# Kernel optimization log

Hardware: AMD Instinct MI355X
Metric: run time of the kernel (lower is better)

Reference implementation:

```python
"""One inference step (DEPTH layers) of a hybrid recurrent decoder trunk: RG-LRU branch and gated-DeltaNet branch run in parallel on the same sandwich-normalised input, each branch widened with a SiLU gate path, projected to D_MODEL, merged by per-channel sigmoid gates from the input, then one output projection.

Inputs:
  x_prompt        (BATCH, SEQ, D_MODEL)        new sequences, positions 0..SEQ-1
  x_sample        (DEC_BATCH, DEC_SEQ, D_MODEL) new tokens at positions PAST_LEN..PAST_LEN+DEC_SEQ-1
  state_lru_conv  (DEPTH, DEC_BATCH, CONV_W-1, LRU_WIDTH)   last 3 pre-conv RG-LRU inputs
  state_lru_h     (DEPTH, DEC_BATCH, LRU_WIDTH)             RG-LRU hidden state
  state_gdn_conv  (DEPTH, DEC_BATCH, CONV_W-1, GDN_QKV_W)   last 3 pre-conv q|k|v rows
  state_gdn_S     (DEPTH, DEC_BATCH, GDN_HEADS, GDN_DK, GDN_DV) delta-rule state matrices
  weights (leading DEPTH axis)
Outputs (tuple):
  y_prompt (BATCH, SEQ, D_MODEL), y_sample (DEC_BATCH, DEC_SEQ, D_MODEL),
  prompt states:  lru_conv (DEPTH,BATCH,3,LRU_WIDTH), lru_h (DEPTH,BATCH,LRU_WIDTH),
                  gdn_conv (DEPTH,BATCH,3,GDN_QKV_W), gdn_S (DEPTH,BATCH,GDN_HEADS,GDN_DK,GDN_DV)
  sample states:  same four arrays with leading dims (DEPTH, DEC_BATCH, ...)
"""
import jax, jax.numpy as jnp
from jax import lax
import numpy as np

D_MODEL = 1024
BATCH = 8
SEQ = 2048
DEPTH = 1
DEC_BATCH = 128
DEC_SEQ = 8
PAST_LEN = 16384

CONV_W = 4
LRU_WIDTH = D_MODEL
LRU_BLOCKS = 8
LRU_BLOCK = LRU_WIDTH // LRU_BLOCKS
LRU_C = 8.0
GDN_HEADS = 8
GDN_DK = 128
GDN_DV = 128
GDN_KEY_W = GDN_HEADS * GDN_DK
GDN_VAL_W = GDN_HEADS * GDN_DV
GDN_QKV_W = 2 * GDN_KEY_W + GDN_VAL_W
GDN_CHUNK = 64
NORM_EPS = 1e-6
IN_SPLITS = (LRU_WIDTH, LRU_WIDTH, GDN_QKV_W, GDN_VAL_W, GDN_HEADS, GDN_HEADS, D_MODEL, D_MODEL)
IN_WIDTH = sum(IN_SPLITS)


def rms_norm(x, gain):
    x32 = x.astype(jnp.float32)
    y = x32 * lax.rsqrt(jnp.mean(x32 * x32, axis=-1, keepdims=True) + NORM_EPS)
    return (y * gain.astype(jnp.float32)).astype(x.dtype)


def l2_normalize(x):
    return x * lax.rsqrt(jnp.sum(x * x, axis=-1, keepdims=True) + NORM_EPS)


def causal_depthwise_conv(x, buf, w):
    T = x.shape[1]
    xp = jnp.concatenate([buf.astype(x.dtype), x], axis=1)
    y = sum(xp[:, i:i + T] * w[i].astype(x.dtype) for i in range(CONV_W))
    return y, xp[:, xp.shape[1] - (CONV_W - 1):]


def rg_lru(xc, h0, reset, wa, ba, wx, bx, a_logit):
    B, T, _ = xc.shape
    x32 = xc.astype(jnp.float32)
    xb = x32.reshape(B, T, LRU_BLOCKS, LRU_BLOCK)
    r = jax.nn.sigmoid(jnp.einsum('btgi,gij->btgj', xb, wa.astype(jnp.float32)).reshape(B, T, LRU_WIDTH) + ba.astype(jnp.float32))
    ig = jax.nn.sigmoid(jnp.einsum('btgi,gij->btgj', xb, wx.astype(jnp.float32)).reshape(B, T, LRU_WIDTH) + bx.astype(jnp.float32))
    log_a = LRU_C * r * jax.nn.log_sigmoid(a_logit.astype(jnp.float32))
    rs = reset[None, :, None]
    a = jnp.where(rs, 0.0, jnp.exp(log_a))
    mult = jnp.where(rs, 1.0, jnp.sqrt(-jnp.expm1(2.0 * log_a)))
    b = mult * ig * x32
    b = b.at[:, 0].add(a[:, 0] * h0)

    def combine(left, right):
        al, bl = left
        ar, br = right
        return al * ar, ar * bl + br

    _, h = lax.associative_scan(combine, (a, b), axis=1)
    return h, h[:, -1]


def gated_delta_rule_chunked(q, k, v, g, beta, S0):
    B, T, H, DK = q.shape
    DV = v.shape[-1]
    C = min(GDN_CHUNK, T)
    n = -(-T // C)
    pad = n * C - T
    if pad:
        def padf(a):
            return jnp.pad(a, [(0, 0), (0, pad)] + [(0, 0)] * (a.ndim - 2))
        q, k, v, g, beta = padf(q), padf(k), padf(v), padf(g), padf(beta)

    def chunks(a):
        a = a.reshape((B, n, C, H) + a.shape[3:])
        return jnp.moveaxis(a, (1, 3), (0, 2))

    qc, kc, vc, bc = chunks(q), chunks(k), chunks(v), chunks(beta)
    gc = jnp.cumsum(chunks(g), axis=-1)
    idx = jnp.arange(C)
    causal = idx[:, None] >= idx[None, :]
    strict = idx[:, None] > idx[None, :]
    diff = gc[..., :, None] - gc[..., None, :]
    decay = jnp.where(causal, jnp.exp(jnp.where(causal, diff, 0.0)), 0.0)
    kb = kc * bc[..., None]
    M = jnp.where(strict, jnp.einsum('nbhik,nbhjk->nbhij', kb, kc) * decay, 0.0)
    P = -M
    Tinv = jnp.broadcast_to(jnp.eye(C, dtype=M.dtype), M.shape)
    for _ in range((C - 1).bit_length()):
        Tinv = Tinv + jnp.einsum('nbhij,nbhjk->nbhik', Tinv, P)
        P = jnp.einsum('nbhij,nbhjk->nbhik', P, P)
    u = jnp.einsum('nbhij,nbhjv->nbhiv', Tinv, vc * bc[..., None])
    w = jnp.einsum('nbhij,nbhjk->nbhik', Tinv, kb * jnp.exp(gc)[..., None])
    a_qk = jnp.where(causal, jnp.einsum('nbhik,nbhjk->nbhij', qc, kc) * decay, 0.0)
    q_dec = qc * jnp.exp(gc)[..., None]
    g_last = gc[..., -1]
    k_dec = kc * jnp.exp(g_last[..., None] - gc)[..., None]

    def step(S, xs):
        q_i, k_i, u_i, w_i, a_i, gl_i = xs
        v_new = u_i - jnp.einsum('bhck,bhkv->bhcv', w_i, S)
        o_i = jnp.einsum('bhck,bhkv->bhcv', q_i, S) + jnp.einsum('bhij,bhjv->bhiv', a_i, v_new)
        S = S * jnp.exp(gl_i)[..., None, None] + jnp.einsum('bhck,bhcv->bhkv', k_i, v_new)
        return S, o_i

    S_final, o = lax.scan(step, S0, (q_dec, k_dec, u, w, a_qk, g_last))
    o = jnp.moveaxis(o, (0, 2), (1, 3)).reshape(B, n * C, H, DV)[:, :T]
    return o, S_final


def hybrid_layer(x, lru_conv_buf, lru_h0, gdn_conv_buf, gdn_S0, start_pos,
                 norm_pre, norm_post, w_in, lru_conv_w, lru_conv_b, lru_wa, lru_ba, lru_wx, lru_bx,
                 lru_a_logit, gdn_conv_w, gdn_A_log, gdn_dt_bias, gdn_norm_w, w_br_lru, w_br_gdn, w_out):
    B, T, _ = x.shape
    u = rms_norm(x, norm_pre)
    z = jnp.einsum('btd,de->bte', u, w_in)
    offsets = np.cumsum(IN_SPLITS)[:-1].tolist()
    lru_x, lru_gate, gdn_qkv, gdn_gate, gdn_b, gdn_a, m_lru, m_gdn = jnp.split(z, offsets, axis=-1)

    lru_xc, lru_conv_new = causal_depthwise_conv(lru_x, lru_conv_buf, lru_conv_w)
    lru_xc = lru_xc + lru_conv_b.astype(x.dtype)
    reset = (jnp.arange(T) + start_pos) == 0
    h, lru_h_new = rg_lru(lru_xc, lru_h0.astype(jnp.float32), reset, lru_wa, lru_ba, lru_wx, lru_bx, lru_a_logit)
    lru_out = h.astype(x.dtype) * jax.nn.silu(lru_gate)

    qkv, gdn_conv_new = causal_depthwise_conv(gdn_qkv, gdn_conv_buf, gdn_conv_w)
    qkv = jax.nn.silu(qkv).astype(jnp.float32)
    q, k, v = jnp.split(qkv, [GDN_KEY_W, 2 * GDN_KEY_W], axis=-1)
    q = l2_normalize(q.reshape(B, T, GDN_HEADS, GDN_DK)) * (GDN_DK ** -0.5)
    k = l2_normalize(k.reshape(B, T, GDN_HEADS, GDN_DK))
    v = v.reshape(B, T, GDN_HEADS, GDN_DV)
    beta = jax.nn.sigmoid(gdn_b.astype(jnp.float32))
    g = -jnp.exp(gdn_A_log.astype(jnp.float32)) * jax.nn.softplus(gdn_a.astype(jnp.float32) + gdn_dt_bias.astype(jnp.float32))
    o, S_new = gated_delta_rule_chunked(q, k, v, g, beta, gdn_S0.astype(jnp.float32))
    o = o * lax.rsqrt(jnp.mean(o * o, axis=-1, keepdims=True) + NORM_EPS) * gdn_norm_w.astype(jnp.float32)
    o = o * jax.nn.silu(gdn_gate.astype(jnp.float32).reshape(B, T, GDN_HEADS, GDN_DV))
    gdn_out = o.reshape(B, T, GDN_VAL_W).astype(x.dtype)

    p_lru = jnp.einsum('bte,ed->btd', lru_out, w_br_lru)
    p_gdn = jnp.einsum('bte,ed->btd', gdn_out, w_br_gdn)
    merged = jax.nn.sigmoid(m_lru) * p_lru + jax.nn.sigmoid(m_gdn) * p_gdn
    y = jnp.einsum('btd,de->bte', merged, w_out)
    x_new = x + rms_norm(y, norm_post)
    return x_new, lru_conv_new, lru_h_new, gdn_conv_new, S_new


def setup_inputs(seed: int = 0) -> dict:
    key = jax.random.key(seed)
    ks = jax.random.split(key, 24)
    f32 = jnp.float32
    nrm = lambda k, shape, s: jax.random.normal(k, shape, f32) * s
    a_u = jax.random.uniform(ks[14], (DEPTH, LRU_WIDTH), f32, 0.9, 0.999)
    dt = jnp.exp(jax.random.uniform(ks[17], (DEPTH, GDN_HEADS), f32, np.log(0.001), np.log(0.1)))
    return {
        "x_prompt": nrm(ks[0], (BATCH, SEQ, D_MODEL), 1.0),
        "x_sample": nrm(ks[1], (DEC_BATCH, DEC_SEQ, D_MODEL), 1.0),
        "state_lru_conv": nrm(ks[2], (DEPTH, DEC_BATCH, CONV_W - 1, LRU_WIDTH), 1.0),
        "state_lru_h": nrm(ks[3], (DEPTH, DEC_BATCH, LRU_WIDTH), 0.5),
        "state_gdn_conv": nrm(ks[4], (DEPTH, DEC_BATCH, CONV_W - 1, GDN_QKV_W), 1.0),
        "state_gdn_S": nrm(ks[5], (DEPTH, DEC_BATCH, GDN_HEADS, GDN_DK, GDN_DV), 0.1),
        "norm_pre": 1.0 + nrm(ks[6], (DEPTH, D_MODEL), 0.05),
        "norm_post": 1.0 + nrm(ks[7], (DEPTH, D_MODEL), 0.05),
        "w_in": nrm(ks[8], (DEPTH, D_MODEL, IN_WIDTH), D_MODEL ** -0.5),
        "lru_conv_w": nrm(ks[9], (DEPTH, CONV_W, LRU_WIDTH), CONV_W ** -0.5),
        "lru_conv_b": nrm(ks[10], (DEPTH, LRU_WIDTH), 0.02),
        "lru_wa": nrm(ks[11], (DEPTH, LRU_BLOCKS, LRU_BLOCK, LRU_BLOCK), LRU_BLOCK ** -0.5),
        "lru_ba": nrm(ks[12], (DEPTH, LRU_WIDTH), 0.02),
        "lru_wx": nrm(ks[13], (DEPTH, LRU_BLOCKS, LRU_BLOCK, LRU_BLOCK), LRU_BLOCK ** -0.5),
        "lru_bx": nrm(ks[15], (DEPTH, LRU_WIDTH), 0.02),
        "lru_a_logit": jnp.log(a_u) - jnp.log1p(-a_u),
        "gdn_conv_w": nrm(ks[16], (DEPTH, CONV_W, GDN_QKV_W), CONV_W ** -0.5),
        "gdn_A_log": jnp.log(jax.random.uniform(ks[18], (DEPTH, GDN_HEADS), f32, 1.0, 16.0)),
        "gdn_dt_bias": dt + jnp.log(-jnp.expm1(-dt)),
        "gdn_norm_w": 1.0 + nrm(ks[19], (DEPTH, GDN_DV), 0.05),
        "w_br_lru": nrm(ks[20], (DEPTH, LRU_WIDTH, D_MODEL), LRU_WIDTH ** -0.5),
        "w_br_gdn": nrm(ks[21], (DEPTH, GDN_VAL_W, D_MODEL), GDN_VAL_W ** -0.5),
        "w_out": nrm(ks[22], (DEPTH, D_MODEL, D_MODEL), D_MODEL ** -0.5),
    }


def reference(x_prompt, x_sample, state_lru_conv, state_lru_h, state_gdn_conv, state_gdn_S,
              norm_pre, norm_post, w_in, lru_conv_w, lru_conv_b, lru_wa, lru_ba, lru_wx, lru_bx,
              lru_a_logit, gdn_conv_w, gdn_A_log, gdn_dt_bias, gdn_norm_w, w_br_lru, w_br_gdn, w_out):
    yp, ys = x_prompt, x_sample
    B = x_prompt.shape[0]
    p_lc, p_lh, p_gc, p_gs = [], [], [], []
    s_lc, s_lh, s_gc, s_gs = [], [], [], []
    for l in range(DEPTH):
        w_l = (norm_pre[l], norm_post[l], w_in[l], lru_conv_w[l], lru_conv_b[l], lru_wa[l], lru_ba[l],
               lru_wx[l], lru_bx[l], lru_a_logit[l], gdn_conv_w[l], gdn_A_log[l], gdn_dt_bias[l],
               gdn_norm_w[l], w_br_lru[l], w_br_gdn[l], w_out[l])
        yp, lc, lh, gc, gs = hybrid_layer(
            yp,
            jnp.zeros((B, CONV_W - 1, LRU_WIDTH), x_prompt.dtype),
            jnp.zeros((B, LRU_WIDTH), jnp.float32),
            jnp.zeros((B, CONV_W - 1, GDN_QKV_W), x_prompt.dtype),
            jnp.zeros((B, GDN_HEADS, GDN_DK, GDN_DV), jnp.float32),
            0, *w_l)
        p_lc.append(lc.astype(state_lru_conv.dtype))
        p_lh.append(lh.astype(state_lru_h.dtype))
        p_gc.append(gc.astype(state_gdn_conv.dtype))
        p_gs.append(gs.astype(state_gdn_S.dtype))
        ys, lc, lh, gc, gs = hybrid_layer(
            ys, state_lru_conv[l], state_lru_h[l], state_gdn_conv[l], state_gdn_S[l], PAST_LEN, *w_l)
        s_lc.append(lc.astype(state_lru_conv.dtype))
        s_lh.append(lh.astype(state_lru_h.dtype))
        s_gc.append(gc.astype(state_gdn_conv.dtype))
        s_gs.append(gs.astype(state_gdn_S.dtype))
    return (yp, ys,
            jnp.stack(p_lc), jnp.stack(p_lh), jnp.stack(p_gc), jnp.stack(p_gs),
            jnp.stack(s_lc), jnp.stack(s_lh), jnp.stack(s_gc), jnp.stack(s_gs))
```

## Files before the change

### kernel.hip

```cpp
#include <hip/hip_runtime.h>
#include <hip/hip_cooperative_groups.h>
#include <cstdio>
#include <cstdint>
namespace cg = cooperative_groups;

#define LAS __attribute__((address_space(3)))
typedef unsigned short bf16_t;
typedef short bf16x8 __attribute__((ext_vector_type(8)));
typedef short s16x4 __attribute__((ext_vector_type(4)));
typedef float f32x4 __attribute__((ext_vector_type(4)));
typedef unsigned u32x4 __attribute__((ext_vector_type(4)));
typedef unsigned u32x2 __attribute__((ext_vector_type(2)));

constexpr int DM = 1024, NROWS = 17408, NPROMPT = 16384, SEQ = 2048;
constexpr int ZW = 4096;
constexpr float EPS = 1e-6f;
constexpr size_t O_Y = 0, O_PLC = 17825792, O_PLH = 17850368, O_PGC = 17858560, O_PGS = 17932288,
                 O_SLC = 18980864, O_SLH = 19374080, O_SGC = 19505152, O_SGS = 20684800;
constexpr size_t MiB = 1u << 20;
constexpr size_t WS_W1T = 0, WS_W2T = 8 * MiB, WS_WBL = 16 * MiB, WS_WBG = 18 * MiB, WS_WO = 20 * MiB, WS_WA = 22 * MiB, WS_WX = 22 * MiB + 262144,
                 WS_BG = 23 * MiB, WS_GC = 25 * MiB, WS_HALO = 26 * MiB, WS_TINV = 31 * MiB, WS_AQK = 48 * MiB, WS_U = 65 * MiB, WS_Z1 = 99 * MiB, WS_BAR = 235 * MiB, WS_END = 236 * MiB;
constexpr int LDS_BYTES = 147456;

struct Args { const float* in[23]; float* out; unsigned char* ws; int ph_lo, ph_hi, flags, pad; };

typedef float f32x2_t __attribute__((ext_vector_type(2)));
typedef __bf16 bf16x2_t __attribute__((ext_vector_type(2)));
__device__ __forceinline__ unsigned cvt_pk_bf16(float lo, float hi) { f32x2_t v = {lo, hi}; bf16x2_t b = __builtin_convertvector(v, bf16x2_t); return __builtin_bit_cast(unsigned, b); }
__device__ __forceinline__ unsigned cvt_pk_bf16_asm(float lo, float hi) { unsigned r; asm volatile("v_cvt_pk_bf16_f32 %0, %1, %2" : "=v"(r) : "v"(lo), "v"(hi)); return r; }
__device__ __forceinline__ float bflo(unsigned w) { return __uint_as_float(w << 16); }
__device__ __forceinline__ float bfhi(unsigned w) { return __uint_as_float(w & 0xffff0000u); }
__device__ __forceinline__ float bf1(bf16_t b) { return __uint_as_float((unsigned)b << 16); }
__device__ __forceinline__ bf16_t f2bf(float f) { return (bf16_t)(cvt_pk_bf16(f, 0.f) & 0xffffu); }
__device__ __forceinline__ float sigmoidf_(float x) { return __builtin_amdgcn_rcpf(1.f + __expf(-x)); }
__device__ __forceinline__ float siluf_(float x) { return x * sigmoidf_(x); }
template <int CTRL> __device__ __forceinline__ float dpp_mov(float v) { return __int_as_float(__builtin_amdgcn_update_dpp(0, __float_as_int(v), CTRL, 0xF, 0xF, true)); }
__device__ __forceinline__ float row16_sum(float v) { v += dpp_mov<0xB1>(v); v += dpp_mov<0x4E>(v); v += dpp_mov<0x141>(v); v += dpp_mov<0x140>(v); return v; }
__device__ __forceinline__ float wave_sum(float v) {
    v = row16_sum(v);
    v += __shfl_xor(v, 16); v += __shfl_xor(v, 32);
    return v;
}
__device__ __forceinline__ void unpack8(const u32x4 w, float* f) {
    f[0] = bflo(w.x); f[1] = bfhi(w.x); f[2] = bflo(w.y); f[3] = bfhi(w.y); f[4] = bflo(w.z); f[5] = bfhi(w.z); f[6] = bflo(w.w); f[7] = bfhi(w.w);
}
__device__ __forceinline__ u32x4 pack8(const float* f) {
    u32x4 w; w.x = cvt_pk_bf16(f[0], f[1]); w.y = cvt_pk_bf16(f[2], f[3]); w.z = cvt_pk_bf16(f[4], f[5]); w.w = cvt_pk_bf16(f[6], f[7]); return w;
}
__device__ __forceinline__ bf16x8 pack_frag(const f32x4 a, const f32x4 b) {
    u32x4 w; w.x = cvt_pk_bf16(a[0], a[1]); w.y = cvt_pk_bf16(a[2], a[3]); w.z = cvt_pk_bf16(b[0], b[1]); w.w = cvt_pk_bf16(b[2], b[3]);
    return __builtin_bit_cast(bf16x8, w);
}
__device__ __forceinline__ bf16x8 lda_perm(const LAS bf16_t* rowp, int s, int fq, bool second) {
    if (second) return *(const LAS bf16x8*)(rowp + 32 * s + 8 * fq);
    const u32x2 lo = *(const LAS u32x2*)(rowp + 32 * s + 8 * fq);
    u32x4 w; w.x = lo.x; w.y = lo.y; w.z = 0u; w.w = 0u; return __builtin_bit_cast(bf16x8, w);
}
__device__ __forceinline__ void st_perm(LAS bf16_t* rowp, int ch, const u32x4 v) {
    const int c4 = ch & 3, f = 32 * (ch >> 2) + (c4 & 1) * 16 + (c4 >> 1) * 4;
    *(LAS u32x2*)(rowp + f) = (u32x2){v.x, v.y};
    *(LAS u32x2*)(rowp + f + 8) = (u32x2){v.z, v.w};
}
__device__ __forceinline__ s16x4 lds_tr(const LAS bf16_t* p) { return __builtin_bit_cast(s16x4, __builtin_amdgcn_ds_read_tr16_b64_v4i16((LAS s16x4*)p)); }

namespace pg8 {
constexpr int BM = 256, BK = 64, HALF = 128, HTB = HALF * BK * 2, STAGE_BYTES = 8 * HTB, NXCD = 8, WGM = 8;
__host__ __device__ __forceinline__ int lds_byte(int r, int c) { const int st = (r >> 4) * 2 + (c >> 5), rr = r & 15, cc = c & 31, ob = rr * 64 + cc * 2; return st * 1024 + (ob ^ (((ob >> 9) & 1) << 5)); }
__host__ __device__ __forceinline__ void stage_rc(int b, int& R, int& C) { const int st = b / 1024, sb = b % 1024, swz = sb ^ (((sb >> 9) & 1) << 5); R = (st >> 1) * 16 + swz / 64; C = (st & 1) * 32 + (swz % 64) / 2; }
__host__ __device__ __forceinline__ int perm32(int rho) { const int n = rho >> 4, i = rho & 15; return 8 * (i >> 2) + 4 * n + (i & 3); }
struct Unit { int pm, pn; };
struct Gemm { const bf16_t* A; const bf16_t* Bt; int M, N, K, lda; };
struct StaticOrder {
    int nM, nN, nwg, G, c;
    __device__ void init(int M, int N, int G_, int c_) { nM = M / BM; nN = N / BM; nwg = nM * nN; G = G_; c = c_; }
    __device__ bool next(int i, Unit& u) const {
        const long L = (long)i * G + c; if (L >= nwg) return false;
        int wgid = (int)L; { const int q = nwg / NXCD, r = nwg % NXCD, xcd = wgid % NXCD, off = wgid / NXCD; wgid = (xcd < r ? xcd * (q + 1) : r * (q + 1) + (xcd - r) * q) + off; }
        const int nig = WGM * nN, gid = wgid / nig, fm = gid * WGM, gsz = (nM - fm) < WGM ? (nM - fm) : WGM;
        u.pm = fm + ((wgid % nig) % gsz); u.pn = (wgid % nig) / gsz; return true;
    }
};
template <int MODE> struct Epi {
    static constexpr bool PERM = true;
    bf16_t* Z1; bf16_t* HALO; float* out;
    __device__ __forceinline__ void operator()(const f32x4 (&acc)[2][2][4][2], const Unit& u, int wr, int wc, int fr, int fq) const {
        const int col0 = u.pn * BM + wc * 32 + 8 * fq;
        if constexpr (MODE == 0 || MODE == 4 || MODE == 5) {
#pragma unroll
        for (int ai = 0; ai < 2; ++ai)
#pragma unroll
            for (int m = 0; m < 4; ++m) {
                const int row = u.pm * BM + ai * HALF + wr * 64 + m * 16 + fr;
                if constexpr (MODE == 0) {
                    bf16_t* rowp = Z1 + (size_t)row * ZW + col0;
                    const bool is_halo = (m == 3) && (fr >= 13) && (row < NPROMPT) && (u.pn >= 4);
                    int cs = -1; float* bl = nullptr; float* bg = nullptr;
                    if (row < NPROMPT) { const int t = row & (SEQ - 1); if (t >= SEQ - 3) { cs = t - (SEQ - 3); const int b = row >> 11; bl = out + O_PLC + (size_t)(b * 3 + cs) * 1024; bg = out + O_PGC + (size_t)(b * 3 + cs) * 3072; } }
                    else { const int t = row & 7; if (t >= 5) { cs = t - 5; const int s = (row - NPROMPT) >> 3; bl = out + O_SLC + (size_t)(s * 3 + cs) * 1024; bg = out + O_SGC + (size_t)(s * 3 + cs) * 3072; } }
#pragma unroll
                    for (int bj = 0; bj < 2; ++bj) {
                        const f32x4 v0 = acc[ai][bj][m][0], v1 = acc[ai][bj][m][1];
                        u32x4 w; w.x = cvt_pk_bf16(v0[0], v0[1]); w.y = cvt_pk_bf16(v0[2], v0[3]); w.z = cvt_pk_bf16(v1[0], v1[1]); w.w = cvt_pk_bf16(v1[2], v1[3]);
                        *(u32x4*)(rowp + bj * HALF) = w;
                        const int col = col0 + bj * HALF;
                        if (is_halo) *(u32x4*)(HALO + (size_t)((row >> 6) * 3 + (fr - 13)) * 3072 + (col - 1024)) = w;
                        if (cs >= 0) { float* d = (u.pn < 4) ? bl + col : bg + (col - 1024); *(f32x4*)d = v0; *(f32x4*)(d + 4) = v1; }
                    }
                } else if constexpr (MODE == 5) {
                    bf16_t* pp = (bf16_t*)out + (size_t)row * 2048 + col0;
#pragma unroll
                    for (int bj = 0; bj < 2; ++bj) {
                        const f32x4 v0 = acc[ai][bj][m][0], v1 = acc[ai][bj][m][1];
                        float o[8] = {v0[0], v0[1], v0[2], v0[3], v1[0], v1[1], v1[2], v1[3]};
#pragma unroll
                        for (int e = 0; e < 8; ++e) o[e] = sigmoidf_(o[e]);
                        *(u32x4*)(pp + bj * HALF) = pack8(o);
                    }
                } else {
                    float* rowp = out + (size_t)row * DM + col0;
#pragma unroll
                    for (int bj = 0; bj < 2; ++bj) { *(f32x4*)(rowp + bj * HALF) = acc[ai][bj][m][0]; *(f32x4*)(rowp + bj * HALF + 4) = acc[ai][bj][m][1]; }
                }
            }
        } else {
            const int cbase = (MODE == 1) ? col0 : 2048 + col0;
            const bool gate = (MODE == 1);
#pragma unroll
            for (int ai = 0; ai < 2; ++ai)
#pragma unroll
                for (int mh = 0; mh < 2; ++mh) {
                    u32x4 tv[2][2], sv[2][2];
#pragma unroll
                    for (int mm = 0; mm < 2; ++mm) {
                        const size_t rowi = (size_t)(u.pm * BM + ai * HALF + wr * 64 + (2 * mh + mm) * 16 + fr);
                        const bf16_t* rowp = Z1 + rowi * ZW + cbase;
                        const bf16_t* parkp = (const bf16_t*)out + rowi * 2048 + col0 + (MODE == 3 ? 1024 : 0);
#pragma unroll
                        for (int bj = 0; bj < 2; ++bj) {
                            if constexpr (MODE == 1) tv[mm][bj] = *(const u32x4*)(rowp + bj * HALF);
                            if constexpr (MODE == 2) tv[mm][bj] = *(const u32x4*)(parkp + bj * HALF);
                            if constexpr (MODE == 3) { tv[mm][bj] = *(const u32x4*)(rowp + bj * HALF); sv[mm][bj] = *(const u32x4*)(parkp + bj * HALF); }
                        }
                    }
#pragma unroll
                    for (int mm = 0; mm < 2; ++mm) {
                        const int m = 2 * mh + mm;
                        bf16_t* rowp = Z1 + (size_t)(u.pm * BM + ai * HALF + wr * 64 + m * 16 + fr) * ZW + cbase;
#pragma unroll
                        for (int bj = 0; bj < 2; ++bj) {
                            const f32x4 v0 = acc[ai][bj][m][0], v1 = acc[ai][bj][m][1];
                            float o[8] = {v0[0], v0[1], v0[2], v0[3], v1[0], v1[1], v1[2], v1[3]};
                            if constexpr (MODE == 1) {
                                if (gate) { float hf[8]; unpack8(tv[mm][bj], hf);
#pragma unroll
                                    for (int e = 0; e < 8; ++e) o[e] = siluf_(o[e]) * hf[e]; }
                                else {
#pragma unroll
                                    for (int e = 0; e < 8; ++e) o[e] = sigmoidf_(o[e]); }
                            } else if constexpr (MODE == 2) { float sf[8]; unpack8(tv[mm][bj], sf);
#pragma unroll
                                for (int e = 0; e < 8; ++e) o[e] *= sf[e];
                            } else { float tf[8], sf[8]; unpack8(tv[mm][bj], tf); unpack8(sv[mm][bj], sf);
#pragma unroll
                                for (int e = 0; e < 8; ++e) o[e] = tf[e] + sf[e] * o[e]; }
                            *(u32x4*)(rowp + bj * HALF) = pack8(o);
                        }
                    }
                }
        }
    }
};

struct SeqOrder {
    int base, step, n, smp;
    __device__ bool next(int i, Unit& u) const {
        if (i >= n) return false;
        const int t = base + i * step;
        if (smp) { u.pm = 64 + (t >> 2); u.pn = t & 3; }
        else { u.pm = (t & 7) * 8 + ((t >> 3) >> 2); u.pn = (t >> 3) & 3; }
        return true;
    }
};
template <class EpiT, class SchedT>
__device__ __forceinline__ void gemm_phase(LAS unsigned char* lds, const Gemm g, const SchedT& S, const EpiT& E) {
    const int tid = threadIdx.x, wid = __builtin_amdgcn_readfirstlane(tid >> 6), lane = tid & 63, wr = wid >> 2, wc = wid & 3, fr = lane & 15, fq = lane >> 4;
    const int K = g.K, nt = K / BK, lda = g.lda;
    unsigned voffA[2], voffB[2];
#pragma unroll
    for (int i = 0; i < 2; ++i) { int R, C; stage_rc(tid * 16 + i * 8192, R, C); const int Rb = EpiT::PERM ? ((R & ~31) + perm32(R & 31)) : R;
        voffA[i] = (unsigned)(R * lda + C) * 2u; voffB[i] = (unsigned)(Rb * K + C) * 2u; }
    const size_t kstep = (size_t)(BK * 2);
    const size_t hsA = (size_t)HALF * lda * 2, hsB = (size_t)HALF * K * 2;
    const size_t tsA = 2 * hsA, tsB = 2 * hsB;
    const unsigned ldsw = (unsigned)wid * 1024u;
    const int aoff = lds_byte(wr * 64 + fr, fq * 8), boff = lds_byte(wc * 32 + fr, fq * 8);
#define PG8_SA(b, h) (((b) * 2 + (h)) * HTB)
#define PG8_SB(b, h) ((4 + (b) * 2 + (h)) * HTB)
#define PG8_STAGE(bufoff, gbase, voff) do { _Pragma("unroll") for (int _i = 0; _i < 2; ++_i) \
        __builtin_amdgcn_global_load_lds((const unsigned*)((const char*)(gbase) + (voff)[_i]), (LAS unsigned*)(lds + (bufoff) + ldsw + _i * 8192), 16, 0, 0); } while (0)
#define PG8_LDA(dst, b, h) do { _Pragma("unroll") for (int m = 0; m < 4; ++m) _Pragma("unroll") for (int k = 0; k < 2; ++k) dst[m][k] = *(const LAS bf16x8*)(lds + PG8_SA(b, h) + aoff + m * 2048 + k * 1024); } while (0)
#define PG8_LDB(dst, b, h) do { _Pragma("unroll") for (int n = 0; n < 2; ++n) _Pragma("unroll") for (int k = 0; k < 2; ++k) dst[n][k] = *(const LAS bf16x8*)(lds + PG8_SB(b, h) + boff + n * 2048 + k * 1024); } while (0)
#define PG8_MMA(ai, bj, At, Bt) do { __builtin_amdgcn_s_setprio(1); _Pragma("unroll") for (int m = 0; m < 4; ++m) _Pragma("unroll") for (int n = 0; n < 2; ++n) _Pragma("unroll") for (int k = 0; k < 2; ++k) \
        acc[ai][bj][m][n] = __builtin_amdgcn_mfma_f32_16x16x32_bf16(Bt[n][k], At[m][k], acc[ai][bj][m][n], 0, 0, 0); __builtin_amdgcn_s_setprio(0); } while (0)
#define PG8_WAIT_V(n) asm volatile("s_waitcnt vmcnt(" #n ")" ::: "memory")
#define PG8_WAIT_L(n) asm volatile("s_waitcnt lgkmcnt(" #n ")" ::: "memory")
#define PG8_BAR __builtin_amdgcn_s_barrier()
#define PG8_SCHED __builtin_amdgcn_sched_barrier(0)
    Unit cur, nxt; int ui = 0;
    if (!S.next(0, cur)) return;
    f32x4 acc[2][2][4][2];
#pragma unroll
    for (int a = 0; a < 2; ++a)
#pragma unroll
        for (int b = 0; b < 2; ++b)
#pragma unroll
            for (int m = 0; m < 4; ++m)
#pragma unroll
                for (int n = 0; n < 2; ++n) acc[a][b][m][n] = (f32x4){0.f, 0.f, 0.f, 0.f};
    bf16x8 At[4][2], B0[2][2], B1[2][2];
    const char* cA = (const char*)g.A + (size_t)cur.pm * tsA; const char* cB = (const char*)g.Bt + (size_t)cur.pn * tsB;
    PG8_STAGE(PG8_SB(0, 0), cB, voffB); PG8_STAGE(PG8_SB(0, 1), cB + hsB, voffB); PG8_STAGE(PG8_SA(0, 0), cA, voffA); PG8_STAGE(PG8_SA(0, 1), cA + hsA, voffA);
    if (wr == 1) PG8_BAR;
    PG8_WAIT_V(2); PG8_BAR;
    PG8_STAGE(PG8_SB(1, 0), cB + kstep, voffB); PG8_STAGE(PG8_SA(1, 0), cA + kstep, voffA); PG8_STAGE(PG8_SB(1, 1), cB + hsB + kstep, voffB);
    PG8_WAIT_V(6); PG8_BAR;
    for (;;) {
        const bool has_next = S.next(ui + 1, nxt);
        const char* nA = has_next ? (const char*)g.A + (size_t)nxt.pm * tsA : cA; const char* nB = has_next ? (const char*)g.Bt + (size_t)nxt.pn * tsB : cB;
        for (int t = 0; t < nt; t += 2) {
            const bool last = (t == nt - 2);
            const char* a1 = cA + (size_t)(t + 1) * kstep;
            const char* a2 = last ? nA : cA + (size_t)(t + 2) * kstep; const char* b2 = last ? nB : cB + (size_t)(t + 2) * kstep;
            const char* a3 = a2 + kstep; const char* b3 = b2 + kstep;
            PG8_LDB(B0, 0, 0); PG8_LDB(B1, 0, 1); PG8_SCHED; PG8_LDA(At, 0, 0); PG8_STAGE(PG8_SA(1, 1), a1 + hsA, voffA);
            PG8_WAIT_V(8); PG8_WAIT_L(0); PG8_BAR; PG8_MMA(0, 0, At, B0); PG8_MMA(0, 1, At, B1); PG8_BAR; PG8_SCHED;
            PG8_LDA(At, 0, 1); PG8_STAGE(PG8_SB(0, 0), b2, voffB); PG8_STAGE(PG8_SB(0, 1), b2 + hsB, voffB); PG8_STAGE(PG8_SA(0, 0), a2, voffA);
            PG8_WAIT_V(8); PG8_WAIT_L(0); PG8_BAR; PG8_MMA(1, 0, At, B0); PG8_MMA(1, 1, At, B1); PG8_BAR; PG8_SCHED;
            PG8_LDB(B0, 1, 0); PG8_LDB(B1, 1, 1); PG8_SCHED; PG8_LDA(At, 1, 0); PG8_STAGE(PG8_SA(0, 1), a2 + hsA, voffA);
            PG8_WAIT_V(8); PG8_WAIT_L(0); PG8_BAR; PG8_MMA(0, 0, At, B0); PG8_MMA(0, 1, At, B1); PG8_BAR; PG8_SCHED;
            PG8_LDA(At, 1, 1); PG8_STAGE(PG8_SB(1, 0), b3, voffB); PG8_STAGE(PG8_SB(1, 1), b3 + hsB, voffB); PG8_STAGE(PG8_SA(1, 0), a3, voffA);
            PG8_WAIT_V(8); PG8_WAIT_L(0); PG8_BAR; PG8_MMA(1, 0, At, B0); PG8_MMA(1, 1, At, B1); PG8_BAR; PG8_SCHED;
        }
        if (wr == 0) PG8_BAR;
        E(acc, cur, wr, wc, fr, fq);
        if (!has_next) break;
#pragma unroll
        for (int a = 0; a < 2; ++a)
#pragma unroll
            for (int b = 0; b < 2; ++b)
#pragma unroll
                for (int m = 0; m < 4; ++m)
#pragma unroll
                    for (int n = 0; n < 2; ++n) acc[a][b][m][n] = (f32x4){0.f, 0.f, 0.f, 0.f};
        cur = nxt; cA = nA; cB = nB; ++ui;
        if (wr == 1) PG8_BAR;
    }
    PG8_WAIT_V(0);
    PG8_BAR;
#undef PG8_SA
#undef PG8_SB
#undef PG8_STAGE
#undef PG8_LDA
#undef PG8_LDB
#undef PG8_MMA
#undef PG8_WAIT_V
#undef PG8_WAIT_L
#undef PG8_BAR
#undef PG8_SCHED
}
}

__device__ __forceinline__ void transpose_item(const float* W, int ldw, int src_col, bf16_t* WTrow, int k0, int lane) {
#pragma unroll
    for (int hf = 0; hf < 2; ++hf) {
        float v[32];
#pragma unroll
        for (int kk = 0; kk < 32; ++kk) v[kk] = W[(size_t)(k0 + hf * 32 + kk) * ldw + src_col + lane];
#pragma unroll
        for (int q = 0; q < 4; ++q) { u32x4 w; w.x = cvt_pk_bf16_asm(v[8 * q], v[8 * q + 1]); w.y = cvt_pk_bf16_asm(v[8 * q + 2], v[8 * q + 3]); w.z = cvt_pk_bf16_asm(v[8 * q + 4], v[8 * q + 5]); w.w = cvt_pk_bf16_asm(v[8 * q + 6], v[8 * q + 7]);
            *(u32x4*)(WTrow + k0 + hf * 32 + 8 * q) = w; }
    }
}
__device__ __forceinline__ void p0_prologue(const Args& a, LAS unsigned char* L) {
    const int tid = threadIdx.x, lane = tid & 63, wave = tid >> 6;
    const int gw = blockIdx.x * 8 + wave, NGW = gridDim.x * 8;
    unsigned char* ws = a.ws;
    const float* w_in = a.in[8];
    for (int it = gw; it < 2880; it += NGW) {
        if (it < 2048) {
            const int which = it >> 10, r = it & 1023, nb = r >> 4, kb = r & 15, n0 = nb * 64;
            int src;
            if (which == 0) src = (n0 < 1024) ? n0 : n0 + 1024;
            else src = (n0 < 1024) ? 1024 + n0 : (n0 < 2048) ? 5120 + (n0 - 1024) : (n0 < 3072) ? 6160 + (n0 - 2048) : 7184 + (n0 - 3072);
            bf16_t* WT = (bf16_t*)(ws + (which ? WS_W2T : WS_W1T));
            transpose_item(w_in, 8208, src, WT + (size_t)(n0 + lane) * 1024, kb * 64, lane);
        } else if (it < 2816) {
            const int r = it - 2048, which = r >> 8, q = r & 255, nb = q >> 4, kb = q & 15;
            const float* W = which == 0 ? a.in[20] : which == 1 ? a.in[21] : a.in[22];
            bf16_t* WT = (bf16_t*)(ws + (which == 0 ? WS_WBL : which == 1 ? WS_WBG : WS_WO));
            transpose_item(W, 1024, nb * 64, WT + (size_t)(nb * 64 + lane) * 1024, kb * 64, lane);
        } else {
            const int r = it - 2816, which = r >> 5, q = r & 31, g = q >> 2, nb = (q >> 1) & 1, kb = q & 1;
            const float* W = (which == 0 ? a.in[11] : a.in[13]) + (size_t)g * 16384;
            bf16_t* WT = (bf16_t*)(ws + (which == 0 ? WS_WA : WS_WX)) + (size_t)g * 16384;
            transpose_item(W, 128, nb * 64, WT + (size_t)(nb * 64 + lane) * 128, kb * 64, lane);
        }
    }
    LAS float* wT = (LAS float*)L;
    for (int idx = tid; idx < 16384; idx += 512) { const int k = idx >> 4, c = idx & 15; wT[c * 1024 + k] = w_in[(size_t)k * 8208 + 6144 + c]; }
    __syncthreads();
    const float* x_p = a.in[0]; const float* x_s = a.in[1]; const float* gain = a.in[6];
    bf16_t* U = (bf16_t*)(ws + WS_U); float* BG = (float*)(ws + WS_BG);
    f32x4 gn[4];
#pragma unroll
    for (int j = 0; j < 4; ++j) gn[j] = ((const f32x4*)gain)[lane + 64 * j];
    for (int m = gw; m < NROWS; m += NGW) {
        const float* xr = (m < NPROMPT) ? x_p + (size_t)m * DM : x_s + (size_t)(m - NPROMPT) * DM;
        f32x4 v[4]; float s = 0.f;
#pragma unroll
        for (int j = 0; j < 4; ++j) { v[j] = ((const f32x4*)xr)[lane + 64 * j]; s += (v[j].x * v[j].x + v[j].y * v[j].y) + (v[j].z * v[j].z + v[j].w * v[j].w); }
        const float rs = rsqrtf(wave_sum(s) * (1.f / DM) + EPS);
#pragma unroll
        for (int j = 0; j < 4; ++j) { v[j] = v[j] * rs * gn[j];
            u32x2 o; o.x = cvt_pk_bf16(v[j].x, v[j].y); o.y = cvt_pk_bf16(v[j].z, v[j].w);
            ((u32x2*)(U + (size_t)m * DM))[lane + 64 * j] = o; }
        float mine = 0.f;
#pragma unroll 1
        for (int c0 = 0; c0 < 16; c0 += 4) {
            float p[4];
#pragma unroll
            for (int cc = 0; cc < 4; ++cc) {
                p[cc] = 0.f;
#pragma unroll
                for (int j = 0; j < 4; ++j) { const f32x4 w = ((const LAS f32x4*)(wT + (c0 + cc) * 1024))[lane + 64 * j]; p[cc] += (v[j].x * w.x + v[j].y * w.y) + (v[j].z * w.z + v[j].w * w.w); }
            }
#pragma unroll
            for (int cc = 0; cc < 4; ++cc) p[cc] = row16_sum(p[cc]);
#pragma unroll
            for (int cc = 0; cc < 4; ++cc) p[cc] += __shfl_xor(p[cc], 16);
#pragma unroll
            for (int cc = 0; cc < 4; ++cc) p[cc] += __shfl_xor(p[cc], 32);
#pragma unroll
            for (int cc = 0; cc < 4; ++cc) if (lane == c0 + cc) mine = p[cc];
        }
        if (lane < 8) BG[(size_t)m * 16 + lane] = 1.f / (1.f + expf(-mine));
        else if (lane < 16) { const int h = lane - 8; const float xx = mine + a.in[18][h]; const float sp = xx > 20.f ? xx : log1pf(expf(xx)); BG[(size_t)m * 16 + lane] = -expf(a.in[17][h]) * sp; }
    }
}

#ifndef DRY_SKIP
#define DRY_SKIP 0
#endif
__device__ __forceinline__ void p2_gdn_local(const Args& a, LAS unsigned char* L, const bool dry) {
    const int tid = threadIdx.x, lane = tid & 63, wave = __builtin_amdgcn_readfirstlane(tid >> 6), fr = lane & 15, fq = lane >> 4;
    LAS bf16_t* QS = (LAS bf16_t*)(L);
    LAS bf16_t* KS = (LAS bf16_t*)(L + 17408);
    LAS float* MS = (LAS float*)(L + 52224);
    LAS bf16_t* AS = (LAS bf16_t*)(L + 68864);
    LAS bf16_t* TS = (LAS bf16_t*)(L + 78080);
    LAS float* GCS = (LAS float*)(L + 87296);
    LAS float* BES = (LAS float*)(L + 87552);
    LAS bf16_t* RAW = (LAS bf16_t*)(L + 87808);
    LAS float* CW = (LAS float*)(L + 140336);
    LAS bf16_t* SH = (LAS bf16_t*)(L + 52224);
    bf16_t* Z1 = (bf16_t*)(a.ws + WS_Z1); const bf16_t* HALO = (const bf16_t*)(a.ws + WS_HALO);
    const float* BG = (const float*)(a.ws + WS_BG); float* GC = (float*)(a.ws + WS_GC);
    bf16_t* TINV = (bf16_t*)(a.ws + WS_TINV); bf16_t* AQK = (bf16_t*)(a.ws + WS_AQK);
    const float* st_gc = a.in[4]; const float* cw = a.in[16];
    u32x4 nr[7];
    int zo[7], lo[7];
#pragma unroll
    for (int k = 0; k < 7; ++k) {
        int q = tid + 512 * k; if (q > 3215) q = 3215;
        const int rr = q / 48, rem = q - rr * 48;
        zo[k] = (rr >= 3 ? rr - 3 : 0) * ZW + (rem >> 4) * 1024 + (rem & 15) * 8;
        lo[k] = rr * 392 + rem * 8;
    }
    const int rr0 = tid / 48;
    const int ho0 = rr0 * 3072 + ((tid - rr0 * 48) >> 4) * 1024 + ((tid - rr0 * 48) & 15) * 8;
    auto prefetch = [&](int u) {
        const int grp = u >> 3, h = u & 7; const bool smp = grp >= 256; const bool nohalo = smp || ((grp & 31) == 0);
        const bf16_t* zb = Z1 + (size_t)grp * 64 * ZW + 1024 + h * 128;
#pragma unroll
        for (int k = 0; k < 7; ++k) {
            const bf16_t* src = zb + zo[k];
            if (k == 0 && rr0 < 3 && !nohalo) src = HALO + (size_t)(grp - 1) * 3 * 3072 + h * 128 + ho0;
            u32x4 v = *(const u32x4*)src;
            if (k == 0 && rr0 < 3 && nohalo) v = (u32x4){0u, 0u, 0u, 0u};
            nr[k] = v;
        }
    };
    int hprev = -1;
    if ((int)blockIdx.x < 2176) prefetch(blockIdx.x);
    for (int u = blockIdx.x; u < 2176; u += gridDim.x) {
        const int grp = u >> 3, h = u & 7; const bool smp = grp >= 256; const int row0 = grp * 64;
        const int t = tid >> 3, p = tid & 7;
        __syncthreads();
#pragma unroll
        for (int k = 0; k < 7; ++k) {
            const int q = tid + 512 * k;
            if (q < 3216) *(LAS u32x4*)(RAW + lo[k]) = nr[k];
        }
        if (h != hprev) {
#pragma unroll
            for (int k = 0; k < 3; ++k) { const int idx = tid + 512 * k, i = idx / 384, c = idx - i * 384; CW[idx] = cw[(size_t)i * 3072 + (c >> 7) * 1024 + h * 128 + (c & 127)]; }
            hprev = h;
        }
        if (smp) {
            for (int idx = tid; idx < 9216; idx += 512) { const int sr = idx / 384, c = idx - sr * 384;
                SH[sr * 392 + c] = f2bf(st_gc[(size_t)((grp - 256) * 24 + sr) * 3072 + (c >> 7) * 1024 + h * 128 + (c & 127)]); }
        }
        if (tid < 64) {
            float g = BG[(size_t)(row0 + tid) * 16 + 8 + h]; const float be = BG[(size_t)(row0 + tid) * 16 + h];
            const int li = smp ? (tid & 7) : tid;
#pragma unroll
            for (int d = 1; d < 64; d <<= 1) { const float o = __shfl_up(g, d); if (li >= d) g += o; }
            GCS[tid] = g; BES[tid] = be; GC[(size_t)(row0 + tid) * 8 + h] = g;
        }
        __syncthreads();
        if (u + (int)gridDim.x < 2176) prefetch(u + gridDim.x);
#pragma unroll 1
        for (int seg = (dry && (DRY_SKIP & 4)) ? 3 : 0; seg < 3; ++seg) {
            float av[16];
#pragma unroll
            for (int e = 0; e < 16; ++e) av[e] = 0.f;
#pragma unroll
            for (int i = 0; i < 4; ++i) {
                const int ts8 = (t & 7) - 3 + i;
                const LAS bf16_t* rp = (smp && ts8 < 0) ? SH + ((t >> 3) * 3 + ts8 + 3) * 392 : RAW + (t + i) * 392;
                rp += seg * 128 + 16 * p;
                float xv[16];
                const u32x4 w0 = *(const LAS u32x4*)rp, w1 = *(const LAS u32x4*)(rp + 8); unpack8(w0, xv); unpack8(w1, xv + 8);
                const LAS float* wp = CW + i * 384 + seg * 128 + 16 * p;
#pragma unroll
                for (int q = 0; q < 4; ++q) { const f32x4 f = *(const LAS f32x4*)(wp + 4 * q); av[4 * q] += f.x * xv[4 * q]; av[4 * q + 1] += f.y * xv[4 * q + 1]; av[4 * q + 2] += f.z * xv[4 * q + 2]; av[4 * q + 3] += f.w * xv[4 * q + 3]; }
            }
            float ss = 0.f;
#pragma unroll
            for (int e = 0; e < 16; ++e) { av[e] = siluf_(av[e]); ss += av[e] * av[e]; }
            ss += __shfl_xor(ss, 1); ss += __shfl_xor(ss, 2); ss += __shfl_xor(ss, 4);
            const float rs = (seg == 2) ? 1.f : rsqrtf(ss + EPS) * (seg == 0 ? 0.08838834764831845f : 1.f);
#pragma unroll
            for (int e = 0; e < 16; ++e) av[e] *= rs;
            LAS bf16_t* d = QS + seg * 8704 + t * 136 + 16 * p;
            *(LAS u32x4*)d = pack8(av); *(LAS u32x4*)(d + 8) = pack8(av + 8);
        }
        __syncthreads();
        if (!dry)
#pragma unroll
        for (int q = 0; q < 6; ++q) {
            const int idx = tid + 512 * q, seg = idx >> 10, r = (idx >> 4) & 63, ch = idx & 15;
            *(u32x4*)(Z1 + (size_t)(row0 + r) * ZW + 1024 + seg * 1024 + h * 128 + ch * 8) = *(const LAS u32x4*)(QS + seg * 8704 + r * 136 + ch * 8);
        }
        if (!(dry && (DRY_SKIP & 2)))
        {
            const int sel = wave >> 2, ti = wave & 3;
            const LAS bf16_t* XA = sel ? QS : KS;
            bf16x8 af[4], bfr[4][4]; float gi[4], bi[4], gj[4];
#pragma unroll
            for (int ks = 0; ks < 4; ++ks) af[ks] = *(const LAS bf16x8*)(XA + (16 * ti + fr) * 136 + 32 * ks + 8 * fq);
#pragma unroll
            for (int tj = 0; tj < 4; ++tj) {
                gj[tj] = GCS[16 * tj + fr];
#pragma unroll
                for (int ks = 0; ks < 4; ++ks) bfr[tj][ks] = *(const LAS bf16x8*)(KS + (16 * tj + fr) * 136 + 32 * ks + 8 * fq);
            }
#pragma unroll
            for (int r = 0; r < 4; ++r) { gi[r] = GCS[16 * ti + 4 * fq + r]; bi[r] = BES[16 * ti + 4 * fq + r]; }
            __builtin_amdgcn_sched_barrier(0);
            f32x4 acc[4];
#pragma unroll
            for (int tj = 0; tj < 4; ++tj) {
                acc[tj] = (f32x4){0.f, 0.f, 0.f, 0.f};
                if (tj <= ti) {
#pragma unroll
                    for (int ks = 0; ks < 4; ++ks) acc[tj] = __builtin_amdgcn_mfma_f32_16x16x32_bf16(af[ks], bfr[tj][ks], acc[tj], 0, 0, 0);
                }
            }
            float ov[4][4];
#pragma unroll
            for (int tj = 0; tj < 4; ++tj)
#pragma unroll
                for (int r = 0; r < 4; ++r) {
                    const int i = 16 * ti + 4 * fq + r, j = 16 * tj + fr;
                    const bool same = smp ? ((i >> 3) == (j >> 3)) : true;
                    const float e = __expf(fminf(gi[r] - gj[tj], 0.f));
                    const bool keep = same && (sel == 0 ? (i > j) : (i >= j));
                    ov[tj][r] = keep ? (sel == 0 ? bi[r] : 1.f) * acc[tj][r] * e : 0.f;
                }
            if (sel == 0) {
#pragma unroll
                for (int tj = 0; tj < 4; ++tj)
#pragma unroll
                    for (int r = 0; r < 4; ++r) MS[(16 * ti + 4 * fq + r) * 65 + 16 * tj + fr] = ov[tj][r];
            } else {
#pragma unroll
                for (int tj = 0; tj < 4; ++tj)
#pragma unroll
                    for (int r = 0; r < 4; ++r) AS[(16 * ti + 4 * fq + r) * 72 + 16 * tj + fr] = f2bf(ov[tj][r]);
            }
        }
        __syncthreads();
        if (!(dry && (DRY_SKIP & 1)))
        {
            float mrow[64];
#pragma unroll
            for (int j = 0; j < 64; ++j) mrow[j] = MS[lane * 65 + j];
            float X[8];
#pragma unroll
            for (int cc = 0; cc < 8; ++cc) X[cc] = (lane == 8 * cc + wave) ? 1.f : 0.f;
#pragma unroll
            for (int j = 0; j < 64; ++j) {
                float sv[8];
#pragma unroll
                for (int cc = 0; cc < 8; ++cc) sv[cc] = (8 * cc <= j) ? __uint_as_float(__builtin_amdgcn_readlane(__float_as_uint(X[cc]), j)) : 0.f;
                const float nm = -mrow[j];
#pragma unroll
                for (int cc = 0; cc < 8; ++cc) if (8 * cc <= j) X[cc] = fmaf(nm, sv[cc], X[cc]);
            }
#pragma unroll
            for (int cc = 0; cc < 8; ++cc) TS[lane * 72 + 8 * cc + wave] = f2bf(X[cc]);
        }
        __syncthreads();
        {
            const int r = tid >> 3, ch = tid & 7;
            const size_t o = ((size_t)u * 64 + r) * 64 + ch * 8;
            *(u32x4*)(TINV + o) = *(const LAS u32x4*)(TS + r * 72 + ch * 8);
            *(u32x4*)(AQK + o) = *(const LAS u32x4*)(AS + r * 72 + ch * 8);
        }
    }
    __syncthreads();
}

__device__ __forceinline__ u32x4 gdn_norm8(const u32x4 o8, const LAS float* part8, const LAS float* nw8) {
    const f32x4 p0 = *(const LAS f32x4*)part8, p1 = *(const LAS f32x4*)(part8 + 4);
    const float tot = ((p0[0] + p0[1]) + (p0[2] + p0[3])) + ((p1[0] + p1[1]) + (p1[2] + p1[3]));
    const float rs = rsqrtf(tot * (1.f / 128.f) + EPS);
    float f[8]; unpack8(o8, f);
#pragma unroll
    for (int e = 0; e < 8; ++e) f[e] = f[e] * rs * nw8[e];
    return pack8(f);
}

template <int MT>
__device__ __forceinline__ void gdn_scan_unit(const Args& a, LAS unsigned char* L, int sq, int h, const bool dry) {
    constexpr bool SMP = (MT == 1);
    constexpr int NR = MT * 16, NS2 = (MT + 1) / 2, NV = SMP ? 8 : 64;
    constexpr int BUFB = 71168;
    const int tid = threadIdx.x, lane = tid & 63, wave = __builtin_amdgcn_readfirstlane(tid >> 6), fr = lane & 15, fq = lane >> 4;
    LAS float* OSS = (LAS float*)(L + 2 * BUFB);
    bf16_t* Z1 = (bf16_t*)(a.ws + WS_Z1);
    const float* BG = (const float*)(a.ws + WS_BG); const float* GC = (const float*)(a.ws + WS_GC);
    const bf16_t* TINV = (const bf16_t*)(a.ws + WS_TINV); const bf16_t* AQK = (const bf16_t*)(a.ws + WS_AQK);
    const int dv = 16 * wave + fr;
    LAS float* NWS = (LAS float*)(L + 2 * BUFB + 2048);
    if (tid < 128) NWS[tid] = a.in[19][tid];
    const LAS float* nw8 = NWS + (tid & 15) * 8;
    f32x4 S[8];
    if (SMP) {
        const float* S0 = a.in[5] + (size_t)(sq * 8 + h) * 16384;
#pragma unroll
        for (int dt = 0; dt < 8; ++dt)
#pragma unroll
            for (int r = 0; r < 4; ++r) S[dt][r] = S0[(size_t)(16 * dt + 4 * fq + r) * 128 + dv];
    } else {
#pragma unroll
        for (int dt = 0; dt < 8; ++dt) S[dt] = (f32x4){0.f, 0.f, 0.f, 0.f};
    }
    const int nch = SMP ? 1 : 32;
    const int o8 = SMP ? (sq & 7) * 8 : 0;
    u32x4 pk[6], pt[2]; float pg = 0.f, pb = 0.f;
    auto load_chunk = [&](int c) {
        const int rowc = SMP ? NPROMPT + sq * 8 : sq * SEQ + 64 * c;
        const int grp = SMP ? 256 + (sq >> 3) : (sq * 32 + c);
#pragma unroll
        for (int q = 0; q < 2; ++q) {
            const int idx = tid + 512 * q, r = idx >> 4, ch = idx & 15;
            const bool ok = SMP ? ((idx < NR * 16) && (r < NV)) : true;
            const int rcl = ok ? r : 0;
#pragma unroll
            for (int seg = 0; seg < 3; ++seg) {
                u32x4 v = *(const u32x4*)(Z1 + (size_t)(rowc + rcl) * ZW + 1024 + seg * 1024 + h * 128 + ch * 8);
                if (!ok) v = (u32x4){0u, 0u, 0u, 0u};
                pk[q * 3 + seg] = v;
            }
        }
        {
            const int r = tid >> 3, ch = tid & 7;
            bool ok; size_t o;
            if (SMP) { ok = (r < 8) && (ch == 0); o = ((size_t)(grp * 8 + h) * 64 + o8 + (ok ? r : 0)) * 64 + o8; }
            else { ok = true; o = ((size_t)(grp * 8 + h) * 64 + r) * 64 + ch * 8; }
            u32x4 v0 = *(const u32x4*)(TINV + o), v1 = *(const u32x4*)(AQK + o);
            if (!ok) { v0 = (u32x4){0u, 0u, 0u, 0u}; v1 = v0; }
            pt[0] = v0; pt[1] = v1;
        }
        if (tid < 64) { const bool ok = tid < NV; const int tc = ok ? tid : 0; pg = GC[(size_t)(rowc + tc) * 8 + h]; pb = BG[(size_t)(rowc + tc) * 16 + h]; if (!ok) { pg = 0.f; pb = 0.f; } }
    };
    auto write_chunk = [&](LAS unsigned char* B) {
        LAS bf16_t* KSb = (LAS bf16_t*)(B); LAS bf16_t* QSb = (LAS bf16_t*)(B + 17408); LAS bf16_t* VSb = (LAS bf16_t*)(B + 34816);
        LAS bf16_t* TSb = (LAS bf16_t*)(B + 52224); LAS bf16_t* ASb = (LAS bf16_t*)(B + 61440);
#pragma unroll
        for (int q = 0; q < 2; ++q) {
            const int idx = tid + 512 * q, r = idx >> 4, ch = idx & 15;
            if (idx < NR * 16) {
                st_perm(QSb + r * 136, ch, pk[q * 3 + 0]);
                st_perm(KSb + r * 136, ch, pk[q * 3 + 1]);
                *(LAS u32x4*)(VSb + r * 136 + ch * 8) = pk[q * 3 + 2];
            }
        }
        { const int r = tid >> 3, ch = tid & 7; if (r < NR) { st_perm(TSb + r * 72, ch, pt[0]); st_perm(ASb + r * 72, ch, pt[1]); } }
        if (tid < 64) { ((LAS float*)(B + 70656))[tid] = pg; ((LAS float*)(B + 70912))[tid] = pb; }
    };
    load_chunk(0);
    write_chunk(L);
    if (nch > 1) load_chunk(1);
#define SB_ __builtin_amdgcn_sched_barrier(0)
    for (int c = 0; c < nch; ++c) {
        const int rowc = SMP ? NPROMPT + sq * 8 : sq * SEQ + 64 * c;
        LAS unsigned char* B = L + (c & 1) * BUFB;
        LAS unsigned char* Bo = L + ((c & 1) ^ 1) * BUFB;
        LAS bf16_t* KS = (LAS bf16_t*)(B); LAS bf16_t* QS = (LAS bf16_t*)(B + 17408); LAS bf16_t* VS = (LAS bf16_t*)(B + 34816);
        LAS bf16_t* TS = (LAS bf16_t*)(B + 52224); LAS bf16_t* AS = (LAS bf16_t*)(B + 61440);
        LAS float* GCS = (LAS float*)(B + 70656); LAS float* BES = (LAS float*)(B + 70912);
        __syncthreads();
        if (c > 0 && !dry) {
            const LAS bf16_t* OSo = (const LAS bf16_t*)(Bo + 17408);
#pragma unroll
            for (int q = 0; q < 2; ++q) {
                const int idx = tid + 512 * q, r = idx >> 4, ch = idx & 15;
                *(u32x4*)(Z1 + (size_t)(rowc - 64 + r) * ZW + 1024 + h * 128 + ch * 8) = gdn_norm8(*(const LAS u32x4*)(OSo + r * 136 + ch * 8), OSS + r * 8, nw8);
            }
        }

        const float gl = GCS[NV - 1];
        bf16x8 Sb[4];
#pragma unroll
        for (int s = 0; s < 4; ++s) Sb[s] = pack_frag(S[2 * s], S[2 * s + 1]);
        f32x4 R[MT], P[MT];
#pragma unroll
        for (int mt = 0; mt < MT; ++mt) {
            bf16x8 fk[4];
#pragma unroll
            for (int s = 0; s < 4; ++s) fk[s] = lda_perm(KS + (16 * mt + fr) * 136, s, fq, true);
            SB_;
            R[mt] = (f32x4){0.f, 0.f, 0.f, 0.f}; P[mt] = (f32x4){0.f, 0.f, 0.f, 0.f};
#pragma unroll
            for (int s = 0; s < 4; ++s) R[mt] = __builtin_amdgcn_mfma_f32_16x16x32_bf16(fk[s], Sb[s], R[mt], 0, 0, 0);
            SB_;
#pragma unroll
            for (int s = 0; s < 4; ++s) fk[s] = lda_perm(QS + (16 * mt + fr) * 136, s, fq, true);
            SB_;
#pragma unroll
            for (int s = 0; s < 4; ++s) P[mt] = __builtin_amdgcn_mfma_f32_16x16x32_bf16(fk[s], Sb[s], P[mt], 0, 0, 0);
            SB_;
        }
        __syncthreads();
        if (c + 1 < nch) write_chunk(Bo);
        SB_;
#pragma unroll
        for (int m0 = 0; m0 < MT; m0 += 2) {
            float gi_[2][4], vi_[2][4], bi_[2][4];
#pragma unroll
            for (int mm = 0; mm < 2; ++mm) if (m0 + mm < MT) {
#pragma unroll
                for (int r = 0; r < 4; ++r) { const int i = 16 * (m0 + mm) + 4 * fq + r; gi_[mm][r] = GCS[i]; bi_[mm][r] = BES[i]; vi_[mm][r] = bf1(VS[i * 136 + dv]); }
            }
            SB_;
#pragma unroll
            for (int mm = 0; mm < 2; ++mm) if (m0 + mm < MT) {
#pragma unroll
                for (int r = 0; r < 4; ++r) {
                    const float e = __expf(gi_[mm][r]);
                    R[m0 + mm][r] = bi_[mm][r] * (vi_[mm][r] - e * R[m0 + mm][r]);
                    P[m0 + mm][r] *= e;
                }
            }
            SB_;
        }
        bf16x8 rb[NS2];
#pragma unroll
        for (int s2 = 0; s2 < NS2; ++s2) rb[s2] = pack_frag(R[2 * s2], (2 * s2 + 1 < MT) ? R[(2 * s2 + 1 < MT) ? 2 * s2 + 1 : 0] : (f32x4){0.f, 0.f, 0.f, 0.f});
        f32x4 Vn[MT];
#pragma unroll
        for (int m0 = 0; m0 < MT; m0 += 2) {
            bf16x8 ft[2][NS2];
#pragma unroll
            for (int mm = 0; mm < 2; ++mm) if (m0 + mm < MT) {
#pragma unroll
                for (int s2 = 0; s2 < NS2; ++s2) ft[mm][s2] = lda_perm(TS + (16 * (m0 + mm) + fr) * 72, s2, fq, 2 * s2 + 1 < MT);
            }
            SB_;
#pragma unroll
            for (int mm = 0; mm < 2; ++mm) if (m0 + mm < MT) {
                Vn[m0 + mm] = (f32x4){0.f, 0.f, 0.f, 0.f};
#pragma unroll
                for (int s2 = 0; s2 < NS2; ++s2) Vn[m0 + mm] = __builtin_amdgcn_mfma_f32_16x16x32_bf16(ft[mm][s2], rb[s2], Vn[m0 + mm], 0, 0, 0);
            }
            SB_;
        }
        const int q4 = fr >> 2, p4 = fr & 3;
        bf16x8 fs[1][2][NS2];
        auto ld_tr = [&](int set, int dt) {
#pragma unroll
            for (int s2 = 0; s2 < NS2; ++s2) {
                const s16x4 lo = lds_tr(KS + (32 * s2 + 4 * fq + q4) * 136 + 32 * (dt >> 1) + 8 * p4 + 4 * (dt & 1));
                s16x4 hi = (s16x4){0, 0, 0, 0};
                if (2 * s2 + 1 < MT) hi = lds_tr(KS + (32 * s2 + 16 + 4 * fq + q4) * 136 + 32 * (dt >> 1) + 8 * p4 + 4 * (dt & 1));
                bf16x8 af; af[0] = lo[0]; af[1] = lo[1]; af[2] = lo[2]; af[3] = lo[3]; af[4] = hi[0]; af[5] = hi[1]; af[6] = hi[2]; af[7] = hi[3];
                fs[set][dt & 1][s2] = af;
            }
        };
        bf16x8 vb[NS2], vdb[NS2];
#pragma unroll
        for (int s2 = 0; s2 < NS2; ++s2) {
            const int m1 = (2 * s2 + 1 < MT) ? 2 * s2 + 1 : 0;
            const f32x4 z = (f32x4){0.f, 0.f, 0.f, 0.f};
            vb[s2] = pack_frag(Vn[2 * s2], (2 * s2 + 1 < MT) ? Vn[m1] : z);
            f32x4 d0, d1;
#pragma unroll
            for (int r = 0; r < 4; ++r) { d0[r] = Vn[2 * s2][r] * __expf(gl - GCS[32 * s2 + 4 * fq + r]); d1[r] = (2 * s2 + 1 < MT) ? Vn[m1][r] * __expf(gl - GCS[32 * s2 + 16 + 4 * fq + r]) : 0.f; }
            vdb[s2] = pack_frag(d0, d1);
        }
#pragma unroll
        for (int m0 = 0; m0 < MT; m0 += 2) {
            bf16x8 fa2[2][NS2];
#pragma unroll
            for (int mm = 0; mm < 2; ++mm) if (m0 + mm < MT) {
#pragma unroll
                for (int s2 = 0; s2 < NS2; ++s2) fa2[mm][s2] = lda_perm(AS + (16 * (m0 + mm) + fr) * 72, s2, fq, 2 * s2 + 1 < MT);
            }
            SB_;
#pragma unroll
            for (int mm = 0; mm < 2; ++mm) if (m0 + mm < MT) {
#pragma unroll
                for (int s2 = 0; s2 < NS2; ++s2) P[m0 + mm] = __builtin_amdgcn_mfma_f32_16x16x32_bf16(fa2[mm][s2], vb[s2], P[m0 + mm], 0, 0, 0);
            }
            SB_;
        }
        {
            const float eg = __expf(gl);
#pragma unroll
            for (int d0 = 0; d0 < 8; d0 += 2) {
                ld_tr(0, d0); ld_tr(0, d0 + 1);
                SB_;
#pragma unroll
                for (int dt = d0; dt < d0 + 2; ++dt) {
                    S[dt] = S[dt] * eg;
#pragma unroll
                    for (int s2 = 0; s2 < NS2; ++s2) S[dt] = __builtin_amdgcn_mfma_f32_16x16x32_bf16(fs[0][dt & 1][s2], vdb[s2], S[dt], 0, 0, 0);
                }
                SB_;
            }
        }
#pragma unroll
        for (int mt = 0; mt < MT; ++mt) {
            f32x4 qv;
#pragma unroll
            for (int r = 0; r < 4; ++r) { qv[r] = row16_sum(P[mt][r] * P[mt][r]); QS[(16 * mt + 4 * fq + r) * 136 + dv] = f2bf(P[mt][r]); }
            if (fr < 4) OSS[(16 * mt + 4 * fq + fr) * 8 + wave] = (fr == 0) ? qv[0] : (fr == 1) ? qv[1] : (fr == 2) ? qv[2] : qv[3];
        }
        if (c + 2 < nch) load_chunk(c + 2);
    }
#undef SB_
    __syncthreads();
    {
        const int rowl = SMP ? NPROMPT + sq * 8 : sq * SEQ + 64 * (nch - 1);
        const LAS bf16_t* OSl = (const LAS bf16_t*)(L + ((nch - 1) & 1) * BUFB + 17408);
#pragma unroll
        for (int q = 0; q < 2; ++q) {
            const int idx = tid + 512 * q, r = idx >> 4, ch = idx & 15;
            if (idx < NR * 16 && r < NV && !dry) *(u32x4*)(Z1 + (size_t)(rowl + r) * ZW + 1024 + h * 128 + ch * 8) = gdn_norm8(*(const LAS u32x4*)(OSl + r * 136 + ch * 8), OSS + r * 8, nw8);
        }
    }
    float* So = a.out + (SMP ? O_SGS : O_PGS) + (size_t)(sq * 8 + h) * 16384;
#pragma unroll
    for (int dt = 0; dt < 8; ++dt)
#pragma unroll
        for (int r = 0; r < 4; ++r) So[(size_t)(16 * dt + 4 * fq + r) * 128 + dv] = S[dt][r];
    __syncthreads();
}

__device__ __forceinline__ void lru_unit(const Args& a, LAS unsigned char* L, bool smp, int bidx, int g, const bool dry) {
    const int tid = threadIdx.x, lane = tid & 63, wave = __builtin_amdgcn_readfirstlane(tid >> 6), fr = lane & 15, fq = lane >> 4;
    LAS float* XC = (LAS float*)(L);
    LAS bf16_t* XB = (LAS bf16_t*)(L + 33792);
    LAS bf16_t* HS = (LAS bf16_t*)(L + 51200);
    LAS bf16_t* RW = (LAS bf16_t*)(L + 68608);
    LAS bf16_t* SH = (LAS bf16_t*)(L + 86832);
    LAS float* CWL = (LAS float*)(L + 93360);
    bf16_t* Z1 = (bf16_t*)(a.ws + WS_Z1);
    const bf16_t* WAT = (const bf16_t*)(a.ws + WS_WA) + (size_t)g * 16384;
    const bf16_t* WXT = (const bf16_t*)(a.ws + WS_WX) + (size_t)g * 16384;
    const float* cw = a.in[9]; const float* cb = a.in[10];
    const int c = 16 * wave + fr, col = g * 128 + c;
    const float ba = a.in[12][col], bx = a.in[14][col];
    const float al = a.in[15][col];
    const float ls = -(al > 0.f ? log1pf(expf(-al)) : (log1pf(expf(al)) - al));
    bf16x8 Bwa[4], Bwx[4];
#pragma unroll
    for (int ks = 0; ks < 4; ++ks) { Bwa[ks] = *(const bf16x8*)(WAT + (size_t)c * 128 + 32 * ks + 8 * fq); Bwx[ks] = *(const bf16x8*)(WXT + (size_t)c * 128 + 32 * ks + 8 * fq); }
    const int ntile = smp ? 1 : 32;
    float carry = 0.f;
    const int t = tid >> 3, p = tid & 7, cc0 = 16 * p, gc0 = g * 128 + cc0;
    for (int idx = tid; idx < 640; idx += 512) { const int i = idx >> 7, cc = idx & 127; CWL[idx] = (i < 4) ? cw[(size_t)i * 1024 + g * 128 + cc] : cb[g * 128 + cc]; }
    if (smp) { for (int idx = tid; idx < 3072; idx += 512) { const int sr = idx >> 7, cc = idx & 127; SH[sr * 136 + cc] = f2bf(a.in[2][(size_t)(bidx * 24 + sr) * 1024 + g * 128 + cc]); } }
    const int row00 = smp ? NPROMPT + bidx * 64 : bidx * SEQ;
    LAS bf16_t* RW2 = (LAS bf16_t*)(L + 95920);
    u32x4 nx0 = *(const u32x4*)(Z1 + (size_t)(row00 + t) * ZW + gc0), nx1 = *(const u32x4*)(Z1 + (size_t)(row00 + t) * ZW + gc0 + 8);
    u32x4 pv0 = (u32x4){0u, 0u, 0u, 0u}, pv1 = pv0;
    *(LAS u32x4*)(RW + (3 + t) * 136 + cc0) = nx0; *(LAS u32x4*)(RW + (3 + t) * 136 + cc0 + 8) = nx1;
    if (t >= 61) { *(LAS u32x4*)(RW + (t - 61) * 136 + cc0) = pv0; *(LAS u32x4*)(RW + (t - 61) * 136 + cc0 + 8) = pv1; }
    pv0 = nx0; pv1 = nx1;
    if (ntile > 1) { nx0 = *(const u32x4*)(Z1 + (size_t)(row00 + 64 + t) * ZW + gc0); nx1 = *(const u32x4*)(Z1 + (size_t)(row00 + 64 + t) * ZW + gc0 + 8); }
    for (int j = 0; j < ntile; ++j) {
        const int rowt = row00 + 64 * j;
        const LAS bf16_t* RWc = (j & 1) ? RW2 : RW;
        __syncthreads();
        {
            float y[16];
#pragma unroll
            for (int q = 0; q < 4; ++q) { const f32x4 f = *(const LAS f32x4*)(CWL + 512 + cc0 + 4 * q); y[4 * q] = f.x; y[4 * q + 1] = f.y; y[4 * q + 2] = f.z; y[4 * q + 3] = f.w; }
#pragma unroll
            for (int i = 0; i < 4; ++i) {
                const int ts8 = (t & 7) - 3 + i;
                const LAS bf16_t* rp = ((smp && ts8 < 0) ? SH + ((t >> 3) * 3 + ts8 + 3) * 136 : RWc + (t + i) * 136) + cc0;
                float xv[16];
                const u32x4 w0 = *(const LAS u32x4*)rp, w1 = *(const LAS u32x4*)(rp + 8); unpack8(w0, xv); unpack8(w1, xv + 8);
#pragma unroll
                for (int q = 0; q < 4; ++q) { const f32x4 f = *(const LAS f32x4*)(CWL + i * 128 + cc0 + 4 * q); y[4 * q] += f.x * xv[4 * q]; y[4 * q + 1] += f.y * xv[4 * q + 1]; y[4 * q + 2] += f.z * xv[4 * q + 2]; y[4 * q + 3] += f.w * xv[4 * q + 3]; }
            }
#pragma unroll
            for (int q = 0; q < 4; ++q) *(LAS f32x4*)(XC + t * 132 + cc0 + 4 * q) = (f32x4){y[4 * q], y[4 * q + 1], y[4 * q + 2], y[4 * q + 3]};
            *(LAS u32x4*)(XB + t * 136 + cc0) = pack8(y); *(LAS u32x4*)(XB + t * 136 + cc0 + 8) = pack8(y + 8);
        }
        if (j > 0 && !dry) {
#pragma unroll
            for (int q = 0; q < 2; ++q) {
                const int idx = tid + 512 * q, r = idx >> 4, ch = idx & 15;
                *(u32x4*)(Z1 + (size_t)(rowt - 64 + r) * ZW + g * 128 + ch * 8) = *(const LAS u32x4*)(HS + r * 136 + ch * 8);
            }
        }
        __syncthreads();
        f32x4 R[4], I[4];
#pragma unroll
        for (int mt = 0; mt < 4; ++mt) {
            bf16x8 fx[4];
#pragma unroll
            for (int ks = 0; ks < 4; ++ks) fx[ks] = *(const LAS bf16x8*)(XB + (16 * mt + fr) * 136 + 32 * ks + 8 * fq);
            __builtin_amdgcn_sched_barrier(0);
            R[mt] = (f32x4){0.f, 0.f, 0.f, 0.f}; I[mt] = (f32x4){0.f, 0.f, 0.f, 0.f};
#pragma unroll
            for (int ks = 0; ks < 4; ++ks) {
                R[mt] = __builtin_amdgcn_mfma_f32_16x16x32_bf16(fx[ks], Bwa[ks], R[mt], 0, 0, 0);
                I[mt] = __builtin_amdgcn_mfma_f32_16x16x32_bf16(fx[ks], Bwx[ks], I[mt], 0, 0, 0);
            }
            __builtin_amdgcn_sched_barrier(0);
        }
        float xc_[4][4];
#pragma unroll
        for (int mt = 0; mt < 4; ++mt)
#pragma unroll
            for (int r = 0; r < 4; ++r) xc_[mt][r] = XC[(16 * mt + 4 * fq + r) * 132 + c];
        __builtin_amdgcn_sched_barrier(0);
        float av[4][4], bv[4][4], Al[4], Bl[4];
#pragma unroll
        for (int mt = 0; mt < 4; ++mt) {
            Al[mt] = 1.f; Bl[mt] = 0.f;
#pragma unroll
            for (int r = 0; r < 4; ++r) {
                const int i = 16 * mt + 4 * fq + r;
                const float rr = sigmoidf_(R[mt][r] + ba);
                const float ig = sigmoidf_(I[mt][r] + bx);
                const float la = 8.f * rr * ls;
                float aa = __expf(la), mult = __builtin_amdgcn_sqrtf(fmaxf(fmaf(-aa, aa, 1.f), 0.f));
                if (!smp && j == 0 && i == 0) { aa = 0.f; mult = 1.f; }
                av[mt][r] = aa; bv[mt][r] = mult * ig * xc_[mt][r];
                Bl[mt] = aa * Bl[mt] + bv[mt][r]; Al[mt] *= aa;
            }
        }
        float Ag[4][4], Bg[4][4];
#pragma unroll
        for (int mt = 0; mt < 4; ++mt)
#pragma unroll
            for (int q = 0; q < 4; ++q) { Ag[mt][q] = __shfl(Al[mt], fr + 16 * q); Bg[mt][q] = __shfl(Bl[mt], fr + 16 * q); }
        float h0v[4] = {0.f, 0.f, 0.f, 0.f};
        if (smp) {
#pragma unroll
            for (int mt = 0; mt < 4; ++mt) h0v[mt] = a.in[3][(size_t)(bidx * 8 + 2 * mt + (fq >> 1)) * 1024 + col];
        }
#pragma unroll
        for (int mt = 0; mt < 4; ++mt) {
            float hin;
            if (smp) {
                hin = h0v[mt];
                const float A_ = (fq == 1) ? Ag[mt][0] : Ag[mt][2], B_ = (fq == 1) ? Bg[mt][0] : Bg[mt][2];
                hin = (fq & 1) ? A_ * hin + B_ : hin;
            } else {
                hin = carry;
#pragma unroll
                for (int q = 0; q < 3; ++q) hin = (q < fq) ? Ag[mt][q] * hin + Bg[mt][q] : hin;
#pragma unroll
                for (int q = 0; q < 4; ++q) carry = Ag[mt][q] * carry + Bg[mt][q];
            }
#pragma unroll
            for (int r = 0; r < 4; ++r) { hin = av[mt][r] * hin + bv[mt][r]; HS[(16 * mt + 4 * fq + r) * 136 + c] = f2bf(hin); }
            if (smp) { if (fq & 1) a.out[O_SLH + (size_t)(bidx * 8 + 2 * mt + (fq >> 1)) * 1024 + col] = hin; }
            else if (j == ntile - 1 && mt == 3 && fq == 3) a.out[O_PLH + (size_t)bidx * 1024 + col] = hin;
        }
        if (j + 1 < ntile) {
            LAS bf16_t* RWn = (j & 1) ? RW : RW2;
            *(LAS u32x4*)(RWn + (3 + t) * 136 + cc0) = nx0; *(LAS u32x4*)(RWn + (3 + t) * 136 + cc0 + 8) = nx1;
            if (t >= 61) { *(LAS u32x4*)(RWn + (t - 61) * 136 + cc0) = pv0; *(LAS u32x4*)(RWn + (t - 61) * 136 + cc0 + 8) = pv1; }
            pv0 = nx0; pv1 = nx1;
            if (j + 2 < ntile) { nx0 = *(const u32x4*)(Z1 + (size_t)(rowt + 128 + t) * ZW + gc0); nx1 = *(const u32x4*)(Z1 + (size_t)(rowt + 128 + t) * ZW + gc0 + 8); }
        }
    }
    __syncthreads();
    {
        const int rowl = row00 + 64 * (ntile - 1);
#pragma unroll
        for (int q = 0; q < 2; ++q) {
            const int idx = tid + 512 * q, r = idx >> 4, ch = idx & 15;
            if (!dry) *(u32x4*)(Z1 + (size_t)(rowl + r) * ZW + g * 128 + ch * 8) = *(const LAS u32x4*)(HS + r * 136 + ch * 8);
        }
    }
    __syncthreads();
}

#ifndef DRY3_SKIP
#define DRY3_SKIP 0
#endif
__device__ __forceinline__ void p3_scans(const Args& a, LAS unsigned char* L, const bool dry) {
    if (!(dry && (DRY3_SKIP & 1))) for (int u = blockIdx.x; u < 64; u += gridDim.x) gdn_scan_unit<4>(a, L, u >> 3, u & 7, dry);
    if (!(dry && (DRY3_SKIP & 2))) for (int u = blockIdx.x; u < 128; u += gridDim.x) if (u >= 64) lru_unit(a, L, false, (u - 64) >> 3, (u - 64) & 7, dry);
    if (gridDim.x >= 256) {
        const int nb = gridDim.x - 128, b = blockIdx.x - 128;
        if (b >= 0) {
            if (!(dry && (DRY3_SKIP & 8))) for (int u = b; u < 128; u += nb) lru_unit(a, L, true, u >> 3, u & 7, dry);
            if (!(dry && (DRY3_SKIP & 4))) for (int u = b; u < 1024; u += nb) gdn_scan_unit<1>(a, L, u >> 3, u & 7, dry);
            pg8::Gemm gm{(const bf16_t*)(a.ws + WS_U), (const bf16_t*)(a.ws + WS_W2T) + (size_t)2048 * 1024, NROWS, 1280, 1024, 1024};
            pg8::StaticOrder Sm; Sm.init(NROWS, 1280, nb, b);
            pg8::Epi<5> Em{nullptr, nullptr, a.out};
            pg8::gemm_phase(L, gm, Sm, Em);
        }
    } else {
        {
            pg8::Gemm gm{(const bf16_t*)(a.ws + WS_U), (const bf16_t*)(a.ws + WS_W2T) + (size_t)2048 * 1024, NROWS, 1280, 1024, 1024};
            pg8::StaticOrder Sm; Sm.init(NROWS, 1280, gridDim.x, blockIdx.x);
            pg8::Epi<5> Em{nullptr, nullptr, a.out};
            pg8::gemm_phase(L, gm, Sm, Em);
        }
        for (int u = blockIdx.x; u < 1152; u += gridDim.x) if (u >= 128) gdn_scan_unit<1>(a, L, (u - 128) >> 3, (u - 128) & 7, dry);
        for (int u = blockIdx.x; u < 1280; u += gridDim.x) if (u >= 1152) lru_unit(a, L, true, (u - 1152) >> 3, (u - 1152) & 7, dry);
    }
}

__device__ __forceinline__ void p7_final(const Args& a, const int row_lo, const int row_hi, const int wblk, const int nblk) {
    const int tid = threadIdx.x, lane = tid & 63, wave = tid >> 6;
    const int gw = row_lo + wblk * 8 + wave, NGW = nblk * 8;
    const float* gain = a.in[7];
    f32x4 gn[4];
#pragma unroll
    for (int j = 0; j < 4; ++j) gn[j] = ((const f32x4*)gain)[lane + 64 * j];
    for (int m = gw; m < row_hi; m += NGW) {
        const float* xr = (m < NPROMPT) ? a.in[0] + (size_t)m * DM : a.in[1] + (size_t)(m - NPROMPT) * DM;
        float* yr = a.out + (size_t)m * DM;
        f32x4 v[4]; float s = 0.f;
#pragma unroll
        for (int j = 0; j < 4; ++j) { v[j] = ((const f32x4*)yr)[lane + 64 * j]; s += (v[j].x * v[j].x + v[j].y * v[j].y) + (v[j].z * v[j].z + v[j].w * v[j].w); }
        const float rs = rsqrtf(wave_sum(s) * (1.f / DM) + EPS);
#pragma unroll
        for (int j = 0; j < 4; ++j) { const f32x4 x = ((const f32x4*)xr)[lane + 64 * j]; ((f32x4*)yr)[lane + 64 * j] = x + v[j] * rs * gn[j]; }
    }
}


#define XB_TMO      128
#define XB_XCNT(j)  (256  + 64 * (j))
#define XB_XSUB(j)  (1280 + 64 * (j))
#define XB_XGEN(j)  (2304 + 64 * (j))
#define XB_TOP      3328
#define XB_TOPGEN   3392
#define XCD_BAR_WORDS 3456
#define XB_SPIN_CAP (1u << 22)
__device__ __forceinline__ unsigned xb_ld(unsigned* p)              { return __hip_atomic_load(p, __ATOMIC_RELAXED, __HIP_MEMORY_SCOPE_AGENT); }
__device__ __forceinline__ unsigned xb_add(unsigned* p, unsigned v) { return __hip_atomic_fetch_add(p, v, __ATOMIC_RELAXED, __HIP_MEMORY_SCOPE_AGENT); }
__device__ __forceinline__ unsigned xb_xcc_id() { return (unsigned)__builtin_amdgcn_s_getreg((3 << 11) | 20) & 0xFu; }
#define XB_SPIN(cond, bar) do { unsigned _sp = 0; while (cond) { __builtin_amdgcn_s_sleep(1); \
    if ((++_sp & 255u) == 0u) { if (xb_ld(&(bar)[XB_TMO])) break; if (_sp > XB_SPIN_CAP) { atomicAdd(&(bar)[XB_TMO], 1u); break; } } } } while (0)
struct XcdBarrier { unsigned* bar; unsigned x; volatile LAS unsigned* st; };
__device__ __forceinline__ XcdBarrier xcd_barrier_post(unsigned* bar, volatile LAS unsigned* st) {
    XcdBarrier b; b.bar = bar; b.x = xb_xcc_id(); b.st = st;
    if (threadIdx.x == 0) (void)xb_add(&bar[XB_XCNT(b.x)], 1u);
    return b;
}
__device__ __forceinline__ void xcd_barrier_complete(unsigned* bar, unsigned x, unsigned& nloc, unsigned& nx) {
    const unsigned G = gridDim.x * gridDim.y * gridDim.z;
    unsigned sum, cnt, mine, sp = 0u;
    for (;;) {
        sum = 0u; cnt = 0u; mine = 0u;
#pragma unroll
        for (unsigned j = 0; j < 16; ++j) { const unsigned c = xb_ld(&bar[XB_XCNT(j)]); sum += c; cnt += (c > 0u) ? 1u : 0u; mine = (j == x) ? c : mine; }
        if (sum == G) break;
        __builtin_amdgcn_s_sleep(1);
        if ((++sp & 255u) == 0u) { if (xb_ld(&bar[XB_TMO])) break; if (sp > XB_SPIN_CAP) { atomicAdd(&bar[XB_TMO], 1u); break; } }
    }
    nloc = mine > 0u ? mine : 1u; nx = cnt > 0u ? cnt : 1u;
}
__device__ __forceinline__ void xcd_barrier(const XcdBarrier& b) {
    asm volatile("s_waitcnt vmcnt(0)" ::: "memory");
    __syncthreads();
    if (threadIdx.x == 0) {
        unsigned* bar = b.bar;
        __builtin_amdgcn_s_waitcnt(0);
        unsigned nloc = b.st[0], nx = b.st[1];
        if (nloc == 0u) { xcd_barrier_complete(bar, b.x, nloc, nx); b.st[0] = nloc; b.st[1] = nx; }
        const unsigned old = xb_add(&bar[XB_XSUB(b.x)], 1u);
        const unsigned gen = old / nloc;
        if (old + 1u == (gen + 1u) * nloc) {
            __builtin_amdgcn_fence(__ATOMIC_RELEASE, "agent");
            asm volatile("s_waitcnt vmcnt(0)" ::: "memory");
            const unsigned og = xb_add(&bar[XB_TOP], 1u);
            const unsigned tg = og / nx;
            if (og + 1u == (tg + 1u) * nx) xb_add(&bar[XB_TOPGEN], 1u);
            else XB_SPIN(xb_ld(&bar[XB_TOPGEN]) == tg, bar);
            __builtin_amdgcn_fence(__ATOMIC_ACQUIRE, "agent");
            xb_add(&bar[XB_XGEN(b.x)], 1u);
            asm volatile("s_waitcnt vmcnt(0)" ::: "memory");
        } else {
            XB_SPIN(xb_ld(&bar[XB_XGEN(b.x)]) == gen, bar);
            __builtin_amdgcn_fence(__ATOMIC_ACQUIRE, "agent");
            asm volatile("s_waitcnt vmcnt(0)" ::: "memory");
        }
    }
    __syncthreads();
}

__global__ void __launch_bounds__(512, 2) hawk_gdn_fwd(Args a) {
    extern __shared__ __attribute__((aligned(16))) unsigned char lds_raw[];
    LAS unsigned char* L = (LAS unsigned char*)lds_raw;
    cg::grid_group grid = cg::this_grid();
    volatile LAS unsigned* xst = (volatile LAS unsigned*)(L + LDS_BYTES - 64);
    if (threadIdx.x < 2) xst[threadIdx.x] = 0u;
    __syncthreads();
    (void)xcd_barrier_post((unsigned*)(a.ws + WS_BAR), xst);
    if (a.flags == 0x7fffffff) grid.sync();
    unsigned char* ws = a.ws;
    bf16_t* Z1 = (bf16_t*)(ws + WS_Z1); bf16_t* U = (bf16_t*)(ws + WS_U);
    const int lo = a.ph_lo, hi = a.ph_hi;
#ifndef PH_MASK
#define PH_MASK 0xff
#endif
#define IN(k) (((PH_MASK >> (k)) & 1) && lo <= (k) && (k) < hi)
#define SEAM(k) do { if (IN(k) && IN((k) + 1)) { XcdBarrier xb_; xb_.bar = (unsigned*)(a.ws + WS_BAR); xb_.x = xb_xcc_id(); xb_.st = (volatile LAS unsigned*)(L + LDS_BYTES - 64); xcd_barrier(xb_); } } while (0)
#ifndef REP0
#define REP0 1
#endif
#ifndef REP1
#define REP1 1
#endif
#ifndef REP6
#define REP6 1
#endif
    if (IN(0)) p0_prologue(a, L);
    SEAM(0);
    if (IN(1)) {
        pg8::Gemm g{U, (const bf16_t*)(ws + WS_W1T), NROWS, 4096, 1024, 1024}; pg8::StaticOrder S; S.init(NROWS, 4096, gridDim.x, blockIdx.x);
        pg8::Epi<0> E{Z1, (bf16_t*)(ws + WS_HALO), a.out};
        pg8::gemm_phase(L, g, S, E);
    }
    SEAM(1);
    if (IN(2)) p2_gdn_local(a, L, false);
    SEAM(2);
    if (IN(3)) p3_scans(a, L, false);
    SEAM(3);
    if (IN(4)) {
        pg8::Gemm g{U, (const bf16_t*)(ws + WS_W2T), NROWS, 2048, 1024, 1024}; pg8::StaticOrder S; S.init(NROWS, 2048, gridDim.x, blockIdx.x);
        pg8::Epi<1> E{Z1, nullptr, a.out};
        pg8::gemm_phase(L, g, S, E);
        if (blockIdx.x >= 32) {
            pg8::Gemm gm{U, (const bf16_t*)(ws + WS_W2T) + (size_t)(2048 + 1280) * 1024, NROWS, 768, 1024, 1024};
            pg8::StaticOrder Sm; Sm.init(NROWS, 768, gridDim.x - 32, blockIdx.x - 32);
            pg8::Epi<5> Em{nullptr, nullptr, (float*)((bf16_t*)a.out + 1280)};
            pg8::gemm_phase(L, gm, Sm, Em);
        }
    }
    SEAM(4);
    const int bid = blockIdx.x;
    const pg8::Gemm gA{Z1, (const bf16_t*)(ws + WS_WBL), NROWS, 1024, 1024, ZW};
    const pg8::Gemm gB{Z1 + 1024, (const bf16_t*)(ws + WS_WBG), NROWS, 1024, 1024, ZW};
    const pg8::Gemm gY{Z1 + 2048, (const bf16_t*)(ws + WS_WO), NROWS, 1024, 1024, ZW};
    const pg8::Epi<2> E2{Z1, nullptr, a.out}; const pg8::Epi<3> E3{Z1, nullptr, a.out}; const pg8::Epi<4> E4{Z1, nullptr, a.out};
    if (IN(5)) {
        const pg8::SeqOrder S{bid, 0, 1, 0};
        pg8::gemm_phase(L, gA, S, E2);
        pg8::gemm_phase(L, gB, S, E3);
    }
    SEAM(5);
    if (IN(6)) {
        if (bid < 16) { const pg8::SeqOrder S{bid, 0, 1, 1}; pg8::gemm_phase(L, gA, S, E2); pg8::gemm_phase(L, gB, S, E3); }
        else { const int d = bid - 16; const pg8::SeqOrder S{d, 240, (d < 16) ? 2 : 1, 0}; pg8::gemm_phase(L, gY, S, E4); }
    }
    SEAM(6);
    if (IN(7)) {
        if (bid < 16) { const pg8::SeqOrder S{bid, 0, 1, 1}; pg8::gemm_phase(L, gY, S, E4); }
        else p7_final(a, 0, NPROMPT, bid - 16, 240);
        { XcdBarrier xb_; xb_.bar = (unsigned*)(a.ws + WS_BAR); xb_.x = xb_xcc_id(); xb_.st = (volatile LAS unsigned*)(L + LDS_BYTES - 64); xcd_barrier(xb_); }
        p7_final(a, NPROMPT, NROWS, bid, 256);
    }
#undef IN
#undef SEAM
}

#ifndef N_LAUNCHES
#define N_LAUNCHES 1
#endif

extern "C" void kernel_launch(void* const* d_in, const int* in_sizes, int n_in, void* d_out, int out_size, void* d_ws, size_t ws_size, hipStream_t stream) {
    static int grid = 0;
    if (grid == 0) {
        if (n_in != 23 || ws_size < WS_END) { fprintf(stderr, "kernel_launch: unexpected inputs (n_in %d, ws %zu)\n", n_in, ws_size); grid = -1; return; }
        int dev = 0, cus = 0, per_cu = 0;
        hipGetDevice(&dev);
        hipDeviceGetAttribute(&cus, hipDeviceAttributeMultiprocessorCount, dev);
        if (hipFuncSetAttribute((const void*)hawk_gdn_fwd, hipFuncAttributeMaxDynamicSharedMemorySize, LDS_BYTES) != hipSuccess) { fprintf(stderr, "kernel_launch: hipFuncSetAttribute failed\n"); }
        if (hipOccupancyMaxActiveBlocksPerMultiprocessor(&per_cu, (const void*)hawk_gdn_fwd, 512, LDS_BYTES) != hipSuccess || per_cu < 1) { fprintf(stderr, "kernel_launch: occupancy query says %d\n", per_cu); per_cu = 1; }
        (void)hipGetLastError();
        grid = 256;
        if (grid <= 0) grid = 256;
    }
    if (grid < 0) return;
    if (hipMemsetAsync((char*)d_ws + WS_BAR, 0, 16384, stream) != hipSuccess) { fprintf(stderr, "kernel_launch: memset of barrier words failed\n"); return; }
    Args a{};
    for (int i = 0; i < 23; ++i) a.in[i] = (const float*)d_in[i];
    a.out = (float*)d_out; a.ws = (unsigned char*)d_ws;
#ifndef PLAN
#define PLAN {0, 8, 0}
#endif
    const int plan[] = PLAN;
    const int nl = (int)(sizeof(plan) / sizeof(int)) / 3;
    for (int li = 0; li < nl; ++li) {
        a.ph_lo = plan[3 * li]; a.ph_hi = plan[3 * li + 1]; a.flags = plan[3 * li + 2];
        void* args[] = {&a};
        hipError_t e = hipLaunchCooperativeKernel((const void*)hawk_gdn_fwd, dim3(grid), dim3(512), args, LDS_BYTES, stream);
        if (e != hipSuccess) { fprintf(stderr, "kernel_launch: cooperative launch failed: %s (grid %d)\n", hipGetErrorString(e), grid); break; }
    }
}
```

Measured before the change: 866.8 us.

## Move decode-row input GEMM and GDN local prep into scan phase with sub-barrier

After: 833.2 us. -3.9%, faster.

```diff
diff --git a/kernel.hip b/kernel.hip
--- a/kernel.hip
+++ b/kernel.hip
@@ -176,7 +176,8 @@
     __device__ bool next(int i, Unit& u) const {
         if (i >= n) return false;
         const int t = base + i * step;
-        if (smp) { u.pm = 64 + (t >> 2); u.pn = t & 3; }
+        if (smp == 2) { u.pm = 64 + (t >> 4); u.pn = t & 15; }
+        else if (smp) { u.pm = 64 + (t >> 2); u.pn = t & 3; }
         else { u.pm = (t & 7) * 8 + ((t >> 3) >> 2); u.pn = (t >> 3) & 3; }
         return true;
     }
@@ -351,7 +352,7 @@
 #ifndef DRY_SKIP
 #define DRY_SKIP 0
 #endif
-__device__ __forceinline__ void p2_gdn_local(const Args& a, LAS unsigned char* L, const bool dry) {
+__device__ __forceinline__ void p2_gdn_local(const Args& a, LAS unsigned char* L, const bool dry, const int u0, const int ustep, const int un) {
     const int tid = threadIdx.x, lane = tid & 63, wave = __builtin_amdgcn_readfirstlane(tid >> 6), fr = lane & 15, fq = lane >> 4;
     LAS bf16_t* QS = (LAS bf16_t*)(L);
     LAS bf16_t* KS = (LAS bf16_t*)(L + 17408);
@@ -391,8 +392,9 @@
         }
     };
     int hprev = -1;
-    if ((int)blockIdx.x < 2176) prefetch(blockIdx.x);
-    for (int u = blockIdx.x; u < 2176; u += gridDim.x) {
+    if (un > 0) prefetch(u0);
+    for (int ui = 0; ui < un; ++ui) {
+        const int u = u0 + ui * ustep;
         const int grp = u >> 3, h = u & 7; const bool smp = grp >= 256; const int row0 = grp * 64;
         const int t = tid >> 3, p = tid & 7;
         __syncthreads();
@@ -418,7 +420,7 @@
             GCS[tid] = g; BES[tid] = be; GC[(size_t)(row0 + tid) * 8 + h] = g;
         }
         __syncthreads();
-        if (u + (int)gridDim.x < 2176) prefetch(u + gridDim.x);
+        if (ui + 1 < un) prefetch(u + ustep);
 #pragma unroll 1
         for (int seg = (dry && (DRY_SKIP & 4)) ? 3 : 0; seg < 3; ++seg) {
             float av[16];
@@ -805,40 +807,39 @@
     for (int idx = tid; idx < 640; idx += 512) { const int i = idx >> 7, cc = idx & 127; CWL[idx] = (i < 4) ? cw[(size_t)i * 1024 + g * 128 + cc] : cb[g * 128 + cc]; }
     if (smp) { for (int idx = tid; idx < 3072; idx += 512) { const int sr = idx >> 7, cc = idx & 127; SH[sr * 136 + cc] = f2bf(a.in[2][(size_t)(bidx * 24 + sr) * 1024 + g * 128 + cc]); } }
     const int row00 = smp ? NPROMPT + bidx * 64 : bidx * SEQ;
-    LAS bf16_t* RW2 = (LAS bf16_t*)(L + 95920);
     u32x4 nx0 = *(const u32x4*)(Z1 + (size_t)(row00 + t) * ZW + gc0), nx1 = *(const u32x4*)(Z1 + (size_t)(row00 + t) * ZW + gc0 + 8);
     u32x4 pv0 = (u32x4){0u, 0u, 0u, 0u}, pv1 = pv0;
-    *(LAS u32x4*)(RW + (3 + t) * 136 + cc0) = nx0; *(LAS u32x4*)(RW + (3 + t) * 136 + cc0 + 8) = nx1;
-    if (t >= 61) { *(LAS u32x4*)(RW + (t - 61) * 136 + cc0) = pv0; *(LAS u32x4*)(RW + (t - 61) * 136 + cc0 + 8) = pv1; }
-    pv0 = nx0; pv1 = nx1;
-    if (ntile > 1) { nx0 = *(const u32x4*)(Z1 + (size_t)(row00 + 64 + t) * ZW + gc0); nx1 = *(const u32x4*)(Z1 + (size_t)(row00 + 64 + t) * ZW + gc0 + 8); }
     for (int j = 0; j < ntile; ++j) {
         const int rowt = row00 + 64 * j;
-        const LAS bf16_t* RWc = (j & 1) ? RW2 : RW;
         __syncthreads();
-        {
-            float y[16];
-#pragma unroll
-            for (int q = 0; q < 4; ++q) { const f32x4 f = *(const LAS f32x4*)(CWL + 512 + cc0 + 4 * q); y[4 * q] = f.x; y[4 * q + 1] = f.y; y[4 * q + 2] = f.z; y[4 * q + 3] = f.w; }
-#pragma unroll
-            for (int i = 0; i < 4; ++i) {
-                const int ts8 = (t & 7) - 3 + i;
-                const LAS bf16_t* rp = ((smp && ts8 < 0) ? SH + ((t >> 3) * 3 + ts8 + 3) * 136 : RWc + (t + i) * 136) + cc0;
-                float xv[16];
-                const u32x4 w0 = *(const LAS u32x4*)rp, w1 = *(const LAS u32x4*)(rp + 8); unpack8(w0, xv); unpack8(w1, xv + 8);
-#pragma unroll
-                for (int q = 0; q < 4; ++q) { const f32x4 f = *(const LAS f32x4*)(CWL + i * 128 + cc0 + 4 * q); y[4 * q] += f.x * xv[4 * q]; y[4 * q + 1] += f.y * xv[4 * q + 1]; y[4 * q + 2] += f.z * xv[4 * q + 2]; y[4 * q + 3] += f.w * xv[4 * q + 3]; }
-            }
-#pragma unroll
-            for (int q = 0; q < 4; ++q) *(LAS f32x4*)(XC + t * 132 + cc0 + 4 * q) = (f32x4){y[4 * q], y[4 * q + 1], y[4 * q + 2], y[4 * q + 3]};
-            *(LAS u32x4*)(XB + t * 136 + cc0) = pack8(y); *(LAS u32x4*)(XB + t * 136 + cc0 + 8) = pack8(y + 8);
-        }
         if (j > 0 && !dry) {
 #pragma unroll
             for (int q = 0; q < 2; ++q) {
                 const int idx = tid + 512 * q, r = idx >> 4, ch = idx & 15;
                 *(u32x4*)(Z1 + (size_t)(rowt - 64 + r) * ZW + g * 128 + ch * 8) = *(const LAS u32x4*)(HS + r * 136 + ch * 8);
             }
+        }
+        *(LAS u32x4*)(RW + (3 + t) * 136 + cc0) = nx0; *(LAS u32x4*)(RW + (3 + t) * 136 + cc0 + 8) = nx1;
+        if (t >= 61) { *(LAS u32x4*)(RW + (t - 61) * 136 + cc0) = pv0; *(LAS u32x4*)(RW + (t - 61) * 136 + cc0 + 8) = pv1; }
+        pv0 = nx0; pv1 = nx1;
+        __syncthreads();
+        if (j + 1 < ntile) { nx0 = *(const u32x4*)(Z1 + (size_t)(rowt + 64 + t) * ZW + gc0); nx1 = *(const u32x4*)(Z1 + (size_t)(rowt + 64 + t) * ZW + gc0 + 8); }
+        {
+            float y[16];
+#pragma unroll
+            for (int q = 0; q < 4; ++q) { const f32x4 f = *(const LAS f32x4*)(CWL + 512 + cc0 + 4 * q); y[4 * q] = f.x; y[4 * q + 1] = f.y; y[4 * q + 2] = f.z; y[4 * q + 3] = f.w; }
+#pragma unroll
+            for (int i = 0; i < 4; ++i) {
+                const int ts8 = (t & 7) - 3 + i;
+                const LAS bf16_t* rp = ((smp && ts8 < 0) ? SH + ((t >> 3) * 3 + ts8 + 3) * 136 : RW + (t + i) * 136) + cc0;
+                float xv[16];
+                const u32x4 w0 = *(const LAS u32x4*)rp, w1 = *(const LAS u32x4*)(rp + 8); unpack8(w0, xv); unpack8(w1, xv + 8);
+#pragma unroll
+                for (int q = 0; q < 4; ++q) { const f32x4 f = *(const LAS f32x4*)(CWL + i * 128 + cc0 + 4 * q); y[4 * q] += f.x * xv[4 * q]; y[4 * q + 1] += f.y * xv[4 * q + 1]; y[4 * q + 2] += f.z * xv[4 * q + 2]; y[4 * q + 3] += f.w * xv[4 * q + 3]; }
+            }
+#pragma unroll
+            for (int q = 0; q < 4; ++q) *(LAS f32x4*)(XC + t * 132 + cc0 + 4 * q) = (f32x4){y[4 * q], y[4 * q + 1], y[4 * q + 2], y[4 * q + 3]};
+            *(LAS u32x4*)(XB + t * 136 + cc0) = pack8(y); *(LAS u32x4*)(XB + t * 136 + cc0 + 8) = pack8(y + 8);
         }
         __syncthreads();
         f32x4 R[4], I[4];
@@ -872,7 +873,7 @@
                 const float rr = sigmoidf_(R[mt][r] + ba);
                 const float ig = sigmoidf_(I[mt][r] + bx);
                 const float la = 8.f * rr * ls;
-                float aa = __expf(la), mult = __builtin_amdgcn_sqrtf(fmaxf(fmaf(-aa, aa, 1.f), 0.f));
+                float aa = __expf(la), mult = sqrtf(fmaxf(fmaf(-aa, aa, 1.f), 0.f));
                 if (!smp && j == 0 && i == 0) { aa = 0.f; mult = 1.f; }
                 av[mt][r] = aa; bv[mt][r] = mult * ig * xc_[mt][r];
                 Bl[mt] = aa * Bl[mt] + bv[mt][r]; Al[mt] *= aa;
@@ -907,13 +908,6 @@
             if (smp) { if (fq & 1) a.out[O_SLH + (size_t)(bidx * 8 + 2 * mt + (fq >> 1)) * 1024 + col] = hin; }
             else if (j == ntile - 1 && mt == 3 && fq == 3) a.out[O_PLH + (size_t)bidx * 1024 + col] = hin;
         }
-        if (j + 1 < ntile) {
-            LAS bf16_t* RWn = (j & 1) ? RW : RW2;
-            *(LAS u32x4*)(RWn + (3 + t) * 136 + cc0) = nx0; *(LAS u32x4*)(RWn + (3 + t) * 136 + cc0 + 8) = nx1;
-            if (t >= 61) { *(LAS u32x4*)(RWn + (t - 61) * 136 + cc0) = pv0; *(LAS u32x4*)(RWn + (t - 61) * 136 + cc0 + 8) = pv1; }
-            pv0 = nx0; pv1 = nx1;
-            if (j + 2 < ntile) { nx0 = *(const u32x4*)(Z1 + (size_t)(rowt + 128 + t) * ZW + gc0); nx1 = *(const u32x4*)(Z1 + (size_t)(rowt + 128 + t) * ZW + gc0 + 8); }
-        }
     }
     __syncthreads();
     {
@@ -926,54 +920,6 @@
     }
     __syncthreads();
 }
-
-#ifndef DRY3_SKIP
-#define DRY3_SKIP 0
-#endif
-__device__ __forceinline__ void p3_scans(const Args& a, LAS unsigned char* L, const bool dry) {
-    if (!(dry && (DRY3_SKIP & 1))) for (int u = blockIdx.x; u < 64; u += gridDim.x) gdn_scan_unit<4>(a, L, u >> 3, u & 7, dry);
-    if (!(dry && (DRY3_SKIP & 2))) for (int u = blockIdx.x; u < 128; u += gridDim.x) if (u >= 64) lru_unit(a, L, false, (u - 64) >> 3, (u - 64) & 7, dry);
-    if (gridDim.x >= 256) {
-        const int nb = gridDim.x - 128, b = blockIdx.x - 128;
-        if (b >= 0) {
-            if (!(dry && (DRY3_SKIP & 8))) for (int u = b; u < 128; u += nb) lru_unit(a, L, true, u >> 3, u & 7, dry);
-            if (!(dry && (DRY3_SKIP & 4))) for (int u = b; u < 1024; u += nb) gdn_scan_unit<1>(a, L, u >> 3, u & 7, dry);
-            pg8::Gemm gm{(const bf16_t*)(a.ws + WS_U), (const bf16_t*)(a.ws + WS_W2T) + (size_t)2048 * 1024, NROWS, 1280, 1024, 1024};
-            pg8::StaticOrder Sm; Sm.init(NROWS, 1280, nb, b);
-            pg8::Epi<5> Em{nullptr, nullptr, a.out};
-            pg8::gemm_phase(L, gm, Sm, Em);
-        }
-    } else {
-        {
-            pg8::Gemm gm{(const bf16_t*)(a.ws + WS_U), (const bf16_t*)(a.ws + WS_W2T) + (size_t)2048 * 1024, NROWS, 1280, 1024, 1024};
-            pg8::StaticOrder Sm; Sm.init(NROWS, 1280, gridDim.x, blockIdx.x);
-            pg8::Epi<5> Em{nullptr, nullptr, a.out};
-            pg8::gemm_phase(L, gm, Sm, Em);
-        }
-        for (int u = blockIdx.x; u < 1152; u += gridDim.x) if (u >= 128) gdn_scan_unit<1>(a, L, (u - 128) >> 3, (u - 128) & 7, dry);
-        for (int u = blockIdx.x; u < 1280; u += gridDim.x) if (u >= 1152) lru_unit(a, L, true, (u - 1152) >> 3, (u - 1152) & 7, dry);
-    }
-}
-
-__device__ __forceinline__ void p7_final(const Args& a, const int row_lo, const int row_hi, const int wblk, const int nblk) {
-    const int tid = threadIdx.x, lane = tid & 63, wave = tid >> 6;
-    const int gw = row_lo + wblk * 8 + wave, NGW = nblk * 8;
-    const float* gain = a.in[7];
-    f32x4 gn[4];
-#pragma unroll
-    for (int j = 0; j < 4; ++j) gn[j] = ((const f32x4*)gain)[lane + 64 * j];
-    for (int m = gw; m < row_hi; m += NGW) {
-        const float* xr = (m < NPROMPT) ? a.in[0] + (size_t)m * DM : a.in[1] + (size_t)(m - NPROMPT) * DM;
-        float* yr = a.out + (size_t)m * DM;
-        f32x4 v[4]; float s = 0.f;
-#pragma unroll
-        for (int j = 0; j < 4; ++j) { v[j] = ((const f32x4*)yr)[lane + 64 * j]; s += (v[j].x * v[j].x + v[j].y * v[j].y) + (v[j].z * v[j].z + v[j].w * v[j].w); }
-        const float rs = rsqrtf(wave_sum(s) * (1.f / DM) + EPS);
-#pragma unroll
-        for (int j = 0; j < 4; ++j) { const f32x4 x = ((const f32x4*)xr)[lane + 64 * j]; ((f32x4*)yr)[lane + 64 * j] = x + v[j] * rs * gn[j]; }
-    }
-}
-
 
 #define XB_TMO      128
 #define XB_XCNT(j)  (256  + 64 * (j))
@@ -988,14 +934,13 @@
 __device__ __forceinline__ unsigned xb_xcc_id() { return (unsigned)__builtin_amdgcn_s_getreg((3 << 11) | 20) & 0xFu; }
 #define XB_SPIN(cond, bar) do { unsigned _sp = 0; while (cond) { __builtin_amdgcn_s_sleep(1); \
     if ((++_sp & 255u) == 0u) { if (xb_ld(&(bar)[XB_TMO])) break; if (_sp > XB_SPIN_CAP) { atomicAdd(&(bar)[XB_TMO], 1u); break; } } } } while (0)
-struct XcdBarrier { unsigned* bar; unsigned x; volatile LAS unsigned* st; };
+struct XcdBarrier { unsigned* bar; unsigned x; volatile LAS unsigned* st; unsigned G; };
 __device__ __forceinline__ XcdBarrier xcd_barrier_post(unsigned* bar, volatile LAS unsigned* st) {
-    XcdBarrier b; b.bar = bar; b.x = xb_xcc_id(); b.st = st;
+    XcdBarrier b; b.bar = bar; b.x = xb_xcc_id(); b.st = st; b.G = 0u;
     if (threadIdx.x == 0) (void)xb_add(&bar[XB_XCNT(b.x)], 1u);
     return b;
 }
-__device__ __forceinline__ void xcd_barrier_complete(unsigned* bar, unsigned x, unsigned& nloc, unsigned& nx) {
-    const unsigned G = gridDim.x * gridDim.y * gridDim.z;
+__device__ __forceinline__ void xcd_barrier_complete(unsigned* bar, unsigned x, unsigned& nloc, unsigned& nx, const unsigned G) {
     unsigned sum, cnt, mine, sp = 0u;
     for (;;) {
         sum = 0u; cnt = 0u; mine = 0u;
@@ -1014,7 +959,7 @@
         unsigned* bar = b.bar;
         __builtin_amdgcn_s_waitcnt(0);
         unsigned nloc = b.st[0], nx = b.st[1];
-        if (nloc == 0u) { xcd_barrier_complete(bar, b.x, nloc, nx); b.st[0] = nloc; b.st[1] = nx; }
+        if (nloc == 0u) { xcd_barrier_complete(bar, b.x, nloc, nx, b.G); b.st[0] = nloc; b.st[1] = nx; }
         const unsigned old = xb_add(&bar[XB_XSUB(b.x)], 1u);
         const unsigned gen = old / nloc;
         if (old + 1u == (gen + 1u) * nloc) {
@@ -1036,14 +981,74 @@
     __syncthreads();
 }
 
+#ifndef DRY3_SKIP
+#define DRY3_SKIP 0
+#endif
+__device__ __forceinline__ void p3_scans(const Args& a, LAS unsigned char* L, const bool dry) {
+    if (!(dry && (DRY3_SKIP & 1))) for (int u = blockIdx.x; u < 64; u += gridDim.x) gdn_scan_unit<4>(a, L, u >> 3, u & 7, dry);
+    if (!(dry && (DRY3_SKIP & 2))) for (int u = blockIdx.x; u < 128; u += gridDim.x) if (u >= 64) lru_unit(a, L, false, (u - 64) >> 3, (u - 64) & 7, dry);
+    if (gridDim.x >= 256) {
+        const int nb = gridDim.x - 128, b = blockIdx.x - 128;
+        if (b >= 0) {
+#define SUBBAR() do { XcdBarrier xb_; xb_.bar = (unsigned*)(a.ws + WS_BAR) + 4096; xb_.x = xb_xcc_id(); xb_.st = (volatile LAS unsigned*)(L + LDS_BYTES - 56); xb_.G = 128u; xcd_barrier(xb_); } while (0)
+            if (b < 64) {
+                const pg8::Gemm g1{(const bf16_t*)(a.ws + WS_U), (const bf16_t*)(a.ws + WS_W1T), NROWS, 4096, 1024, 1024};
+                const pg8::Epi<0> E1{(bf16_t*)(a.ws + WS_Z1), (bf16_t*)(a.ws + WS_HALO), a.out};
+                const pg8::SeqOrder S1{b, 0, 1, 2};
+                pg8::gemm_phase(L, g1, S1, E1);
+            }
+            SUBBAR();
+            p2_gdn_local(a, L, false, 2048 + b, 128, 1);
+            SUBBAR();
+#undef SUBBAR
+            if (!(dry && (DRY3_SKIP & 8))) for (int u = b; u < 128; u += nb) lru_unit(a, L, true, u >> 3, u & 7, dry);
+            if (!(dry && (DRY3_SKIP & 4))) for (int u = b; u < 1024; u += nb) gdn_scan_unit<1>(a, L, u >> 3, u & 7, dry);
+            pg8::Gemm gm{(const bf16_t*)(a.ws + WS_U), (const bf16_t*)(a.ws + WS_W2T) + (size_t)2048 * 1024, NROWS, 1280, 1024, 1024};
+            pg8::StaticOrder Sm; Sm.init(NROWS, 1280, nb, b);
+            pg8::Epi<5> Em{nullptr, nullptr, a.out};
+            pg8::gemm_phase(L, gm, Sm, Em);
+        }
+    } else {
+        {
+            pg8::Gemm gm{(const bf16_t*)(a.ws + WS_U), (const bf16_t*)(a.ws + WS_W2T) + (size_t)2048 * 1024, NROWS, 1280, 1024, 1024};
+            pg8::StaticOrder Sm; Sm.init(NROWS, 1280, gridDim.x, blockIdx.x);
+            pg8::Epi<5> Em{nullptr, nullptr, a.out};
+            pg8::gemm_phase(L, gm, Sm, Em);
+        }
+        for (int u = blockIdx.x; u < 1152; u += gridDim.x) if (u >= 128) gdn_scan_unit<1>(a, L, (u - 128) >> 3, (u - 128) & 7, dry);
+        for (int u = blockIdx.x; u < 1280; u += gridDim.x) if (u >= 1152) lru_unit(a, L, true, (u - 1152) >> 3, (u - 1152) & 7, dry);
+    }
+}
+
+__device__ __forceinline__ void p7_final(const Args& a, const int row_lo, const int row_hi, const int wblk, const int nblk) {
+    const int tid = threadIdx.x, lane = tid & 63, wave = tid >> 6;
+    const int gw = row_lo + wblk * 8 + wave, NGW = nblk * 8;
+    const float* gain = a.in[7];
+    f32x4 gn[4];
+#pragma unroll
+    for (int j = 0; j < 4; ++j) gn[j] = ((const f32x4*)gain)[lane + 64 * j];
+    for (int m = gw; m < row_hi; m += NGW) {
+        const float* xr = (m < NPROMPT) ? a.in[0] + (size_t)m * DM : a.in[1] + (size_t)(m - NPROMPT) * DM;
+        float* yr = a.out + (size_t)m * DM;
+        f32x4 v[4]; float s = 0.f;
+#pragma unroll
+        for (int j = 0; j < 4; ++j) { v[j] = ((const f32x4*)yr)[lane + 64 * j]; s += (v[j].x * v[j].x + v[j].y * v[j].y) + (v[j].z * v[j].z + v[j].w * v[j].w); }
+        const float rs = rsqrtf(wave_sum(s) * (1.f / DM) + EPS);
+#pragma unroll
+        for (int j = 0; j < 4; ++j) { const f32x4 x = ((const f32x4*)xr)[lane + 64 * j]; ((f32x4*)yr)[lane + 64 * j] = x + v[j] * rs * gn[j]; }
+    }
+}
+
+
 __global__ void __launch_bounds__(512, 2) hawk_gdn_fwd(Args a) {
     extern __shared__ __attribute__((aligned(16))) unsigned char lds_raw[];
     LAS unsigned char* L = (LAS unsigned char*)lds_raw;
     cg::grid_group grid = cg::this_grid();
     volatile LAS unsigned* xst = (volatile LAS unsigned*)(L + LDS_BYTES - 64);
-    if (threadIdx.x < 2) xst[threadIdx.x] = 0u;
+    if (threadIdx.x < 4) xst[threadIdx.x] = 0u;
     __syncthreads();
     (void)xcd_barrier_post((unsigned*)(a.ws + WS_BAR), xst);
+    if (blockIdx.x >= 128) (void)xcd_barrier_post((unsigned*)(a.ws + WS_BAR) + 4096, xst + 2);
     if (a.flags == 0x7fffffff) grid.sync();
     unsigned char* ws = a.ws;
     bf16_t* Z1 = (bf16_t*)(ws + WS_Z1); bf16_t* U = (bf16_t*)(ws + WS_U);
@@ -1052,7 +1057,7 @@
 #define PH_MASK 0xff
 #endif
 #define IN(k) (((PH_MASK >> (k)) & 1) && lo <= (k) && (k) < hi)
-#define SEAM(k) do { if (IN(k) && IN((k) + 1)) { XcdBarrier xb_; xb_.bar = (unsigned*)(a.ws + WS_BAR); xb_.x = xb_xcc_id(); xb_.st = (volatile LAS unsigned*)(L + LDS_BYTES - 64); xcd_barrier(xb_); } } while (0)
+#define SEAM(k) do { if (IN(k) && IN((k) + 1)) { XcdBarrier xb_; xb_.bar = (unsigned*)(a.ws + WS_BAR); xb_.x = xb_xcc_id(); xb_.st = (volatile LAS unsigned*)(L + LDS_BYTES - 64); xb_.G = gridDim.x; xcd_barrier(xb_); } } while (0)
 #ifndef REP0
 #define REP0 1
 #endif
@@ -1065,12 +1070,12 @@
     if (IN(0)) p0_prologue(a, L);
     SEAM(0);
     if (IN(1)) {
-        pg8::Gemm g{U, (const bf16_t*)(ws + WS_W1T), NROWS, 4096, 1024, 1024}; pg8::StaticOrder S; S.init(NROWS, 4096, gridDim.x, blockIdx.x);
+        pg8::Gemm g{U, (const bf16_t*)(ws + WS_W1T), NROWS, 4096, 1024, 1024}; pg8::StaticOrder S; S.init(NPROMPT, 4096, gridDim.x, blockIdx.x);
         pg8::Epi<0> E{Z1, (bf16_t*)(ws + WS_HALO), a.out};
         pg8::gemm_phase(L, g, S, E);
     }
     SEAM(1);
-    if (IN(2)) p2_gdn_local(a, L, false);
+    if (IN(2)) p2_gdn_local(a, L, false, blockIdx.x, 256, 8);
     SEAM(2);
     if (IN(3)) p3_scans(a, L, false);
     SEAM(3);
@@ -1105,7 +1110,7 @@
     if (IN(7)) {
         if (bid < 16) { const pg8::SeqOrder S{bid, 0, 1, 1}; pg8::gemm_phase(L, gY, S, E4); }
         else p7_final(a, 0, NPROMPT, bid - 16, 240);
-        { XcdBarrier xb_; xb_.bar = (unsigned*)(a.ws + WS_BAR); xb_.x = xb_xcc_id(); xb_.st = (volatile LAS unsigned*)(L + LDS_BYTES - 64); xcd_barrier(xb_); }
+        { XcdBarrier xb_; xb_.bar = (unsigned*)(a.ws + WS_BAR); xb_.x = xb_xcc_id(); xb_.st = (volatile LAS unsigned*)(L + LDS_BYTES - 64); xb_.G = gridDim.x; xcd_barrier(xb_); }
         p7_final(a, NPROMPT, NROWS, bid, 256);
     }
 #undef IN
@@ -1130,7 +1135,7 @@
         if (grid <= 0) grid = 256;
     }
     if (grid < 0) return;
-    if (hipMemsetAsync((char*)d_ws + WS_BAR, 0, 16384, stream) != hipSuccess) { fprintf(stderr, "kernel_launch: memset of barrier words failed\n"); return; }
+    if (hipMemsetAsync((char*)d_ws + WS_BAR, 0, 32768, stream) != hipSuccess) { fprintf(stderr, "kernel_launch: memset of barrier words failed\n"); return; }
     Args a{};
     for (int i = 0; i < 23; ++i) a.in[i] = (const float*)d_in[i];
     a.out = (float*)d_out; a.ws = (unsigned char*)d_ws;
```
